# Kernel tuning notes

Measured on AMD Instinct MI355X. Metric: run time of the kernel, lower is better.

The kernel has to match this reference:

```python
"""One inference step (DEPTH layers) of a hybrid autoregressive decoder.

Each layer: RMSNorm -> ONE combined input projection whose columns are partitioned into two
parallel head groups reading the same normalised input:
  group A: stick-breaking attention (SB_HEADS heads, strictly causal, no positional encoding,
           swept in 128-query blocks), beta = sigmoid(q.k/sqrt(d) + c_h) with a learned
           per-head logit offset c_h, per-head RMSNorm on its output
  group B: gated DeltaNet (GDN_HEADS heads, causal depthwise conv width 4 + SiLU on q/k/v,
           L2-normalised q/k, per-head decay g = -exp(A_log) * softplus(a + dt_bias),
           beta = sigmoid(b), chunked WY form, gated per-head RMSNorm output)
concatenated over head groups -> ONE output projection -> residual add;
RMSNorm -> gated MLP whose gate branch passes a causal depthwise conv (width 3) before SiLU
-> residual add; Gemma-3n style per-layer input embedding: (p[i] @ W_p) * sigmoid(RMSNorm(h) @ W_g)
added to the residual; final RMSNorm.

Inputs
  x_prompt (BATCH, SEQ, D_MODEL), x_sample (DEC_BATCH, DEC_SEQ, D_MODEL)
  cache_sb_k, cache_sb_v (DEPTH, N_POOL, PAGE_SIZE, SB_HEADS, HEAD_DIM)   paged K/V pool
  page_table (DEC_BATCH, N_PAGES) int32, N_PAGES = PAST_LEN // PAGE_SIZE
  state_gdn_conv (DEPTH, DEC_BATCH, GDN_CONV-1, GDN_CONV_CH)   last pre-conv q/k/v rows
  state_gdn_rec  (DEPTH, DEC_BATCH, GDN_HEADS, HEAD_DIM, HEAD_DIM)   delta-rule state (k x v)
  state_ffn_conv (DEPTH, DEC_BATCH, FFN_CONV-1, D_FF)   last up-projected gate rows
  p_prompt (DEPTH, BATCH, SEQ, PLE_DIM), p_sample (DEPTH, DEC_BATCH, DEC_SEQ, PLE_DIM)
  weights stacked over DEPTH (final_norm unstacked)
Returns the tuple
  (y_prompt (BATCH, SEQ, D_MODEL), y_sample (DEC_BATCH, DEC_SEQ, D_MODEL),
   sb_k_prompt, sb_v_prompt (DEPTH, BATCH, SEQ, SB_HEADS, HEAD_DIM),
   gdn_conv_prompt (DEPTH, BATCH, GDN_CONV-1, GDN_CONV_CH),
   gdn_rec_prompt (DEPTH, BATCH, GDN_HEADS, HEAD_DIM, HEAD_DIM),
   ffn_conv_prompt (DEPTH, BATCH, FFN_CONV-1, D_FF),
   sb_k_sample, sb_v_sample (DEPTH, DEC_BATCH, DEC_SEQ, SB_HEADS, HEAD_DIM),
   gdn_conv_sample (DEPTH, DEC_BATCH, GDN_CONV-1, GDN_CONV_CH),
   gdn_rec_sample (DEPTH, DEC_BATCH, GDN_HEADS, HEAD_DIM, HEAD_DIM),
   ffn_conv_sample (DEPTH, DEC_BATCH, FFN_CONV-1, D_FF))
"""
import jax, jax.numpy as jnp
from jax import lax
import numpy as np

D_MODEL = 2048
BATCH = 2
SEQ = 4096
DEPTH = 1
DEC_BATCH = 8
DEC_SEQ = 1
PAST_LEN = 16384
PAGE_SIZE = 128

HEAD_DIM = 128
N_MIX_HEADS = D_MODEL // HEAD_DIM
SB_HEADS = N_MIX_HEADS // 2
GDN_HEADS = N_MIX_HEADS - SB_HEADS
SB_WIDTH = SB_HEADS * HEAD_DIM
GDN_WIDTH = GDN_HEADS * HEAD_DIM
MIX_WIDTH = SB_WIDTH + GDN_WIDTH
SB_BLOCK = 128
SB_SCALE = HEAD_DIM ** -0.5
SB_LOGIT_BIAS_INIT = -8.0
GDN_CONV = 4
GDN_CONV_CH = 3 * GDN_WIDTH
GDN_CHUNK = 64
D_FF = ((8 * D_MODEL // 3 + 127) // 128) * 128
FFN_CONV = 3
PLE_DIM = 256
EPS = 1e-6

O_SB_Q = 0
O_SB_K = O_SB_Q + SB_WIDTH
O_SB_V = O_SB_K + SB_WIDTH
O_GDN_QKV = O_SB_V + SB_WIDTH
O_GDN_Z = O_GDN_QKV + GDN_CONV_CH
O_GDN_A = O_GDN_Z + GDN_WIDTH
O_GDN_B = O_GDN_A + GDN_HEADS
IN_COLS = O_GDN_B + GDN_HEADS


def rms_norm(x, w):
    x32 = x.astype(jnp.float32)
    y = x32 * lax.rsqrt(jnp.mean(x32 * x32, axis=-1, keepdims=True) + EPS)
    return (y * w.astype(jnp.float32)).astype(x.dtype)


def l2_normalize(x):
    return x * lax.rsqrt(jnp.sum(x * x, axis=-1, keepdims=True) + 1e-6)


def causal_dwconv(xh, w):
    width = w.shape[0]
    t = xh.shape[1] - (width - 1)
    y = xh[:, 0:t] * w[0]
    for j in range(1, width):
        y = y + xh[:, j:j + t] * w[j]
    return y.astype(xh.dtype)


def sb_block(q_blk, k, v, logit_bias, q_start):
    tq, tk = q_blk.shape[1], k.shape[1]
    z = (jnp.einsum('bqhd,bkhd->bhqk', q_blk, k).astype(jnp.float32) * SB_SCALE
         + logit_bias.astype(jnp.float32)[None, :, None, None])
    qpos = q_start + jnp.arange(tq)
    kpos = jnp.arange(tk)
    valid = kpos[None, :] < qpos[:, None]
    log_beta = jax.nn.log_sigmoid(z)
    log_1m_beta = jnp.where(valid, log_beta - z, 0.0)
    between = lax.cumsum(log_1m_beta, axis=3, reverse=True) - log_1m_beta
    a = jnp.where(valid, jnp.exp(log_beta + between), 0.0)
    return jnp.einsum('bhqk,bkhd->bqhd', a.astype(v.dtype), v)


def sb_attention(q, k, v, logit_bias, q_offset):
    tq, tk = q.shape[1], k.shape[1]
    outs = []
    for start in range(0, tq, SB_BLOCK):
        stop = min(start + SB_BLOCK, tq)
        kend = min(tk, q_offset + stop)
        outs.append(sb_block(q[:, start:stop], k[:, :kend], v[:, :kend], logit_bias,
                             q_offset + start))
    return jnp.concatenate(outs, axis=1)


def to_chunks(x):
    b, tp, h = x.shape[:3]
    x = x.reshape((b, tp // GDN_CHUNK, GDN_CHUNK, h) + x.shape[3:])
    return jnp.moveaxis(x, (1, 3), (0, 2))


def gdn_chunked(q, k, v, g, beta, s0):
    b, t, h, dv = v.shape
    pad = (-t) % GDN_CHUNK
    if pad:
        padt = lambda a: jnp.pad(a, [(0, 0), (0, pad)] + [(0, 0)] * (a.ndim - 2))
        q, k, v, g, beta = padt(q), padt(k), padt(v), padt(g), padt(beta)
    q, k, v, g, beta = to_chunks(q), to_chunks(k), to_chunks(v), to_chunks(g), to_chunks(beta)
    gc = jnp.cumsum(g, axis=-1)
    kb = k * beta[..., None]
    vb = v * beta[..., None]
    idx = jnp.arange(GDN_CHUNK)
    tri = idx[:, None] >= idx[None, :]
    strict = idx[:, None] > idx[None, :]
    diff = gc[..., :, None] - gc[..., None, :]
    decay = jnp.where(tri, jnp.exp(jnp.where(tri, diff, 0.0)), 0.0)
    low = jnp.where(strict, jnp.einsum('nbhcd,nbhsd->nbhcs', kb, k) * decay, 0.0)
    unit_low = low + jnp.eye(GDN_CHUNK, dtype=low.dtype)
    rhs = jnp.concatenate([vb, kb * jnp.exp(gc)[..., None]], axis=-1)
    sol = lax.linalg.triangular_solve(unit_low, rhs, left_side=True, lower=True,
                                      unit_diagonal=True)
    u, w = sol[..., :dv], sol[..., dv:]
    qk = jnp.einsum('nbhcd,nbhsd->nbhcs', q, k) * decay

    def step(s, inp):
        q_i, k_i, u_i, w_i, qk_i, gc_i = inp
        v_new = u_i - jnp.einsum('bhcd,bhde->bhce', w_i, s)
        o_i = (jnp.einsum('bhcd,bhde->bhce', q_i * jnp.exp(gc_i)[..., None], s)
               + jnp.einsum('bhcs,bhse->bhce', qk_i, v_new))
        g_last = gc_i[..., -1:]
        s = (s * jnp.exp(g_last)[..., None]
             + jnp.einsum('bhcd,bhce->bhde', k_i * jnp.exp(g_last - gc_i)[..., None], v_new))
        return s, o_i

    s_final, o = lax.scan(step, s0, (q, k, u, w, qk, gc))
    o = jnp.moveaxis(o, (0, 2), (1, 3)).reshape(b, -1, h, dv)[:, :t]
    return o, s_final


def layer_forward(x, p, k_past, v_past, gdn_conv_hist, gdn_s0, ffn_conv_hist, q_offset,
                  attn_norm, w_in, sb_logit_bias, sb_out_norm, gdn_conv_w, gdn_a_log,
                  gdn_dt_bias, gdn_out_norm, w_out, ffn_norm, w_ffn_gate, w_ffn_up,
                  ffn_conv_w, w_ffn_down, ple_norm, w_ple_gate, w_ple_proj):
    b, t, _ = x.shape
    f32 = jnp.float32
    a = rms_norm(x, attn_norm)
    proj = a @ w_in

    sb_q = proj[..., O_SB_Q:O_SB_Q + SB_WIDTH].reshape(b, t, SB_HEADS, HEAD_DIM)
    sb_k = proj[..., O_SB_K:O_SB_K + SB_WIDTH].reshape(b, t, SB_HEADS, HEAD_DIM)
    sb_v = proj[..., O_SB_V:O_SB_V + SB_WIDTH].reshape(b, t, SB_HEADS, HEAD_DIM)
    if k_past is None:
        k_all, v_all = sb_k, sb_v
    else:
        k_all = jnp.concatenate([k_past.astype(sb_k.dtype), sb_k], axis=1)
        v_all = jnp.concatenate([v_past.astype(sb_v.dtype), sb_v], axis=1)
    o_sb = rms_norm(sb_attention(sb_q, k_all, v_all, sb_logit_bias, q_offset), sb_out_norm)

    conv_in = proj[..., O_GDN_QKV:O_GDN_QKV + GDN_CONV_CH]
    hist = jnp.concatenate([gdn_conv_hist.astype(conv_in.dtype), conv_in], axis=1)
    new_gdn_conv = hist[:, hist.shape[1] - (GDN_CONV - 1):]
    c = jax.nn.silu(causal_dwconv(hist, gdn_conv_w).astype(f32))
    gq = c[..., 0:GDN_WIDTH].reshape(b, t, GDN_HEADS, HEAD_DIM)
    gk = c[..., GDN_WIDTH:2 * GDN_WIDTH].reshape(b, t, GDN_HEADS, HEAD_DIM)
    gv = c[..., 2 * GDN_WIDTH:3 * GDN_WIDTH].reshape(b, t, GDN_HEADS, HEAD_DIM)
    gq = l2_normalize(gq) * (HEAD_DIM ** -0.5)
    gk = l2_normalize(gk)
    a_in = proj[..., O_GDN_A:O_GDN_A + GDN_HEADS].astype(f32)
    g = -jnp.exp(gdn_a_log.astype(f32)) * jax.nn.softplus(a_in + gdn_dt_bias.astype(f32))
    beta = jax.nn.sigmoid(proj[..., O_GDN_B:O_GDN_B + GDN_HEADS].astype(f32))
    o_gdn, s_new = gdn_chunked(gq, gk, gv, g, beta, gdn_s0.astype(f32))
    z = proj[..., O_GDN_Z:O_GDN_Z + GDN_WIDTH].reshape(b, t, GDN_HEADS, HEAD_DIM).astype(f32)
    o_gdn = rms_norm(o_gdn, gdn_out_norm) * jax.nn.silu(z)

    mix = jnp.concatenate([o_sb.reshape(b, t, SB_WIDTH).astype(x.dtype),
                           o_gdn.reshape(b, t, GDN_WIDTH).astype(x.dtype)], axis=-1)
    h = x + mix @ w_out

    f = rms_norm(h, ffn_norm)
    gate_pre = f @ w_ffn_gate
    ghist = jnp.concatenate([ffn_conv_hist.astype(gate_pre.dtype), gate_pre], axis=1)
    new_ffn_conv = ghist[:, ghist.shape[1] - (FFN_CONV - 1):]
    gate = causal_dwconv(ghist, ffn_conv_w)
    h = h + (jax.nn.silu(gate) * (f @ w_ffn_up)) @ w_ffn_down

    ple_gate = jax.nn.sigmoid(rms_norm(h, ple_norm) @ w_ple_gate)
    h = h + (p @ w_ple_proj) * ple_gate
    return h, sb_k, sb_v, new_gdn_conv, s_new.astype(gdn_s0.dtype), new_ffn_conv


def setup_inputs(seed: int = 0) -> dict:
    key = jax.random.key(seed)
    ks = jax.random.split(key, 32)
    f32 = jnp.float32
    n_pages = PAST_LEN // PAGE_SIZE
    n_pool = (DEC_BATCH * n_pages * 5) // 4

    def nrm(k, shape, scale=1.0):
        return jax.random.normal(k, shape, f32) * scale

    def gain(k, shape):
        return 1.0 + 0.01 * jax.random.normal(k, shape, f32)

    page_table = jax.random.permutation(ks[0], n_pool)[:DEC_BATCH * n_pages]
    page_table = page_table.reshape(DEC_BATCH, n_pages).astype(jnp.int32)
    dt = jnp.exp(jax.random.uniform(ks[1], (DEPTH, GDN_HEADS), f32,
                                    float(np.log(1e-3)), float(np.log(1e-1))))
    gdn_dt_bias = dt + jnp.log(-jnp.expm1(-dt))
    gdn_a_log = jnp.log(jax.random.uniform(ks[2], (DEPTH, GDN_HEADS), f32, 1.0, 16.0))
    return {
        'x_prompt': nrm(ks[3], (BATCH, SEQ, D_MODEL)),
        'x_sample': nrm(ks[4], (DEC_BATCH, DEC_SEQ, D_MODEL)),
        'cache_sb_k': nrm(ks[5], (DEPTH, n_pool, PAGE_SIZE, SB_HEADS, HEAD_DIM)),
        'cache_sb_v': nrm(ks[6], (DEPTH, n_pool, PAGE_SIZE, SB_HEADS, HEAD_DIM)),
        'page_table': page_table,
        'state_gdn_conv': nrm(ks[7], (DEPTH, DEC_BATCH, GDN_CONV - 1, GDN_CONV_CH)),
        'state_gdn_rec': nrm(ks[8], (DEPTH, DEC_BATCH, GDN_HEADS, HEAD_DIM, HEAD_DIM), 0.1),
        'state_ffn_conv': nrm(ks[9], (DEPTH, DEC_BATCH, FFN_CONV - 1, D_FF)),
        'p_prompt': nrm(ks[10], (DEPTH, BATCH, SEQ, PLE_DIM)),
        'p_sample': nrm(ks[11], (DEPTH, DEC_BATCH, DEC_SEQ, PLE_DIM)),
        'attn_norm': gain(ks[12], (DEPTH, D_MODEL)),
        'w_in': nrm(ks[13], (DEPTH, D_MODEL, IN_COLS), D_MODEL ** -0.5),
        'sb_logit_bias': SB_LOGIT_BIAS_INIT + 0.1 * jax.random.normal(ks[27], (DEPTH, SB_HEADS), f32),
        'sb_out_norm': gain(ks[14], (DEPTH, HEAD_DIM)),
        'gdn_conv_w': nrm(ks[15], (DEPTH, GDN_CONV, GDN_CONV_CH), GDN_CONV ** -0.5),
        'gdn_a_log': gdn_a_log,
        'gdn_dt_bias': gdn_dt_bias,
        'gdn_out_norm': gain(ks[16], (DEPTH, HEAD_DIM)),
        'w_out': nrm(ks[17], (DEPTH, MIX_WIDTH, D_MODEL), MIX_WIDTH ** -0.5),
        'ffn_norm': gain(ks[18], (DEPTH, D_MODEL)),
        'w_ffn_gate': nrm(ks[19], (DEPTH, D_MODEL, D_FF), D_MODEL ** -0.5),
        'w_ffn_up': nrm(ks[20], (DEPTH, D_MODEL, D_FF), D_MODEL ** -0.5),
        'ffn_conv_w': nrm(ks[21], (DEPTH, FFN_CONV, D_FF), FFN_CONV ** -0.5),
        'w_ffn_down': nrm(ks[22], (DEPTH, D_FF, D_MODEL), D_FF ** -0.5),
        'ple_norm': gain(ks[23], (DEPTH, D_MODEL)),
        'w_ple_gate': nrm(ks[24], (DEPTH, D_MODEL, D_MODEL), D_MODEL ** -0.5),
        'w_ple_proj': nrm(ks[25], (DEPTH, PLE_DIM, D_MODEL), PLE_DIM ** -0.5),
        'final_norm': gain(ks[26], (D_MODEL,)),
    }


def reference(x_prompt, x_sample, cache_sb_k, cache_sb_v, page_table, state_gdn_conv,
              state_gdn_rec, state_ffn_conv, p_prompt, p_sample, attn_norm, w_in,
              sb_logit_bias, sb_out_norm, gdn_conv_w, gdn_a_log, gdn_dt_bias, gdn_out_norm,
              w_out, ffn_norm, w_ffn_gate, w_ffn_up, ffn_conv_w, w_ffn_down, ple_norm,
              w_ple_gate, w_ple_proj, final_norm):
    bp = x_prompt.shape[0]
    bs = x_sample.shape[0]
    past_len = page_table.shape[1] * cache_sb_k.shape[2]
    hp, hs = x_prompt, x_sample
    out_p = ([], [], [], [], [])
    out_s = ([], [], [], [], [])
    for i in range(DEPTH):
        lw = (attn_norm[i], w_in[i], sb_logit_bias[i], sb_out_norm[i], gdn_conv_w[i],
              gdn_a_log[i], gdn_dt_bias[i], gdn_out_norm[i], w_out[i], ffn_norm[i],
              w_ffn_gate[i], w_ffn_up[i], ffn_conv_w[i], w_ffn_down[i], ple_norm[i],
              w_ple_gate[i], w_ple_proj[i])
        hp, *st_p = layer_forward(
            hp, p_prompt[i], None, None,
            jnp.zeros((bp, GDN_CONV - 1, GDN_CONV_CH), hp.dtype),
            jnp.zeros((bp, GDN_HEADS, HEAD_DIM, HEAD_DIM), hp.dtype),
            jnp.zeros((bp, FFN_CONV - 1, D_FF), hp.dtype), 0, *lw)
        for lst, s in zip(out_p, st_p):
            lst.append(s)
        k_past = cache_sb_k[i][page_table].reshape(bs, past_len, SB_HEADS, HEAD_DIM)
        v_past = cache_sb_v[i][page_table].reshape(bs, past_len, SB_HEADS, HEAD_DIM)
        hs, *st_s = layer_forward(
            hs, p_sample[i], k_past, v_past, state_gdn_conv[i], state_gdn_rec[i],
            state_ffn_conv[i], past_len, *lw)
        for lst, s in zip(out_s, st_s):
            lst.append(s)
    y_prompt = rms_norm(hp, final_norm)
    y_sample = rms_norm(hs, final_norm)
    sb_k_p, sb_v_p, gdn_conv_p, gdn_rec_p, ffn_conv_p = [jnp.stack(l, axis=0) for l in out_p]
    sb_k_s, sb_v_s, gdn_conv_s, gdn_rec_s, ffn_conv_s = [jnp.stack(l, axis=0) for l in out_s]
    return (y_prompt, y_sample, sb_k_p, sb_v_p, gdn_conv_p, gdn_rec_p, ffn_conv_p,
            sb_k_s, sb_v_s, gdn_conv_s, gdn_rec_s, ffn_conv_s)
```

## Files before the change

kernel.hip:

```cpp
#include <hip/hip_runtime.h>
#include <cstdio>
#include <cstdint>

#ifndef MK_N_LAUNCHES
#define MK_N_LAUNCHES 1
#endif

namespace pg8 {
#define PG8_LAS __attribute__((address_space(3)))
typedef unsigned short bf16_t;
typedef short bf16x8 __attribute__((ext_vector_type(8)));
typedef float f32x4 __attribute__((ext_vector_type(4)));
typedef unsigned u32x4 __attribute__((ext_vector_type(4)));
constexpr int BM = 256, BK = 64, HALF = 128, HTB = HALF * BK * 2  , STAGE_BYTES = 8 * HTB, NXCD = 8, WGM = 8;

__host__ __device__ __forceinline__ int lds_byte(int r, int c) { const int st = (r >> 4) * 2 + (c >> 5), rr = r & 15, cc = c & 31, ob = rr * 64 + cc * 2; return st * 1024 + (ob ^ (((ob >> 9) & 1) << 5)); }
__host__ __device__ __forceinline__ void stage_rc(int b, int& R, int& C) { const int st = b / 1024, sb = b % 1024, swz = sb ^ (((sb >> 9) & 1) << 5); R = (st >> 1) * 16 + swz / 64; C = (st & 1) * 32 + (swz % 64) / 2; }
__host__ __device__ __forceinline__ int perm32(int rho) { const int n = rho >> 4, i = rho & 15; return 8 * (i >> 2) + 4 * n + (i & 3); }

struct Unit { int pm, pn; };
struct Gemm { const bf16_t* A; const bf16_t* Bt; int M, N, K; };

struct StaticOrder {
    int nM, nN, nwg, G, c;
    __host__ __device__ void init(int M, int N, int G_, int c_) { nM = M / BM; nN = N / BM; nwg = nM * nN; G = G_; c = c_; }
    __host__ __device__ bool next(int i, Unit& u) const {
        const long L = (long)i * G + c; if (L >= nwg) return false;
        int wgid = (int)L; { const int q = nwg / NXCD, r = nwg % NXCD, xcd = wgid % NXCD, off = wgid / NXCD; wgid = (xcd < r ? xcd * (q + 1) : r * (q + 1) + (xcd - r) * q) + off; }
        const int nig = WGM * nN, gid = wgid / nig, fm = gid * WGM, gsz = (nM - fm) < WGM ? (nM - fm) : WGM;
        u.pm = fm + ((wgid % nig) % gsz); u.pn = (wgid % nig) / gsz; return true;
    }
    __device__ __forceinline__ void a_ready(const Unit&) const {}
    __device__ __forceinline__ void done(const Unit&) const {}
};

__device__ __forceinline__ unsigned cvt_pk_bf16(float lo, float hi) { unsigned r; asm volatile("v_cvt_pk_bf16_f32 %0, %1, %2" : "=v"(r) : "v"(lo), "v"(hi)); return r; }
template <class Epi, class Sched, bool ALIGN_EPI = false, bool SP2 = false>
__device__ __forceinline__ void gemm_phase(PG8_LAS unsigned char* lds, const Gemm g, const Sched& S, const Epi& E) {
    const int tid = threadIdx.x, wid = __builtin_amdgcn_readfirstlane(tid >> 6), lane = tid & 63, wr = wid >> 2, wc = wid & 3, fr = lane & 15, fq = lane >> 4;
    const int K = g.K, nt = K / BK;
    unsigned voffA[2], voffB[2];
#pragma unroll
    for (int i = 0; i < 2; ++i) { int R, C; stage_rc(tid * 16 + i * 8192, R, C); const int Rb = Epi::PERM ? ((R & ~31) + perm32(R & 31)) : R;
        voffA[i] = (unsigned)(R * K + C) * 2u; voffB[i] = (unsigned)(Rb * K + C) * 2u; }
    const size_t kstep = (size_t)(BK * 2);
    const size_t hstep = (size_t)HALF * K * 2;
    const size_t tstep = 2 * hstep;
    const unsigned ldsw = (unsigned)wid * 1024u;
    const int aoff = lds_byte(wr * 64 + fr, fq * 8), boff = lds_byte(wc * 32 + fr, fq * 8);
#define PG8_SA(b, h) (((b) * 2 + (h)) * HTB)
#define PG8_SB(b, h) ((4 + (b) * 2 + (h)) * HTB)
#define PG8_STAGE(bufoff, gbase, voff) do { _Pragma("unroll") for (int _i = 0; _i < 2; ++_i) \
        __builtin_amdgcn_global_load_lds((const unsigned*)((const char*)(gbase) + (voff)[_i]), (PG8_LAS unsigned*)(lds + (bufoff) + ldsw + _i * 8192), 16, 0, 0); } while (0)
#define PG8_LDA(dst, b, h) do { _Pragma("unroll") for (int m = 0; m < 4; ++m) _Pragma("unroll") for (int k = 0; k < 2; ++k) dst[m][k] = *(const PG8_LAS bf16x8*)(lds + PG8_SA(b, h) + aoff + m * 2048 + k * 1024); } while (0)
#define PG8_LDB(dst, b, h) do { _Pragma("unroll") for (int n = 0; n < 2; ++n) _Pragma("unroll") for (int k = 0; k < 2; ++k) dst[n][k] = *(const PG8_LAS bf16x8*)(lds + PG8_SB(b, h) + boff + n * 2048 + k * 1024); } while (0)
#define PG8_MMA(ai, bj, At, Bt) do { __builtin_amdgcn_s_setprio(1); _Pragma("unroll") for (int m = 0; m < 4; ++m) _Pragma("unroll") for (int n = 0; n < 2; ++n) _Pragma("unroll") for (int k = 0; k < 2; ++k) \
        acc[ai][bj][m][n] = __builtin_amdgcn_mfma_f32_16x16x32_bf16(Bt[n][k], At[m][k], acc[ai][bj][m][n], 0, 0, 0); __builtin_amdgcn_s_setprio(0); } while (0)
#define PG8_WAIT_V(n) asm volatile("s_waitcnt vmcnt(" #n ")" ::: "memory")
#define PG8_WAIT_L(n) asm volatile("s_waitcnt lgkmcnt(" #n ")" ::: "memory")
#define PG8_BAR __builtin_amdgcn_s_barrier()
#define PG8_SCHED __builtin_amdgcn_sched_barrier(0)
    Unit cur, nxt; int ui = 0;
    if (!S.next(0, cur)) return;
    f32x4 acc[2][2][4][2];
#pragma unroll
    for (int a = 0; a < 2; ++a)
#pragma unroll
        for (int b = 0; b < 2; ++b)
#pragma unroll
            for (int m = 0; m < 4; ++m)
#pragma unroll
                for (int n = 0; n < 2; ++n) acc[a][b][m][n] = (f32x4){0.f, 0.f, 0.f, 0.f};
    bf16x8 At[4][2], B0[2][2], B1[2][2];
    const char* cA = (const char*)g.A + (size_t)cur.pm * tstep; const char* cB = (const char*)g.Bt + (size_t)cur.pn * tstep;
    S.a_ready(cur);
    if constexpr (SP2) {
        PG8_STAGE(PG8_SB(0, 0), cB, voffB); PG8_STAGE(PG8_SB(0, 1), cB + hstep, voffB); PG8_STAGE(PG8_SA(0, 0), cA, voffA); PG8_STAGE(PG8_SA(0, 1), cA + hstep, voffA);
        if (wr == 1) PG8_BAR;
        PG8_WAIT_V(2); PG8_BAR;
        PG8_STAGE(PG8_SB(1, 0), cB + kstep, voffB); PG8_STAGE(PG8_SA(1, 0), cA + kstep, voffA); PG8_STAGE(PG8_SB(1, 1), cB + hstep + kstep, voffB);
        PG8_WAIT_V(6); PG8_BAR;
    } else {
        PG8_STAGE(PG8_SB(0, 0), cB, voffB); PG8_STAGE(PG8_SA(0, 0), cA, voffA); PG8_STAGE(PG8_SB(0, 1), cB + hstep, voffB); PG8_STAGE(PG8_SA(0, 1), cA + hstep, voffA);
        if (wr == 1) PG8_BAR;
        PG8_WAIT_V(4); PG8_BAR;
        PG8_STAGE(PG8_SB(1, 0), cB + kstep, voffB); PG8_STAGE(PG8_SA(1, 0), cA + kstep, voffA); PG8_STAGE(PG8_SB(1, 1), cB + hstep + kstep, voffB);
        PG8_WAIT_V(6); PG8_BAR;
    }
    for (;;) {
        const bool has_next = S.next(ui + 1, nxt);
        const char* nA = has_next ? (const char*)g.A + (size_t)nxt.pm * tstep : cA; const char* nB = has_next ? (const char*)g.Bt + (size_t)nxt.pn * tstep : cB;
        for (int t = 0; t < nt; t += 2) {
            const bool last = (t == nt - 2);
            const char* a1 = cA + (size_t)(t + 1) * kstep;
            const char* a2 = last ? nA : cA + (size_t)(t + 2) * kstep; const char* b2 = last ? nB : cB + (size_t)(t + 2) * kstep;
            const char* a3 = a2 + kstep; const char* b3 = b2 + kstep;
            if (last && has_next) S.a_ready(nxt);
            if constexpr (SP2) {
            PG8_LDB(B0, 0, 0); PG8_LDB(B1, 0, 1); PG8_SCHED; PG8_LDA(At, 0, 0); PG8_STAGE(PG8_SA(1, 1), a1 + hstep, voffA);
            PG8_WAIT_V(8); PG8_WAIT_L(0); PG8_BAR; PG8_MMA(0, 0, At, B0); PG8_MMA(0, 1, At, B1); PG8_BAR; PG8_SCHED;
            PG8_LDA(At, 0, 1); PG8_STAGE(PG8_SB(0, 0), b2, voffB); PG8_STAGE(PG8_SB(0, 1), b2 + hstep, voffB); PG8_STAGE(PG8_SA(0, 0), a2, voffA);
            PG8_WAIT_V(8); PG8_WAIT_L(0); PG8_BAR; PG8_MMA(1, 0, At, B0); PG8_MMA(1, 1, At, B1); PG8_BAR; PG8_SCHED;
            PG8_LDB(B0, 1, 0); PG8_LDB(B1, 1, 1); PG8_SCHED; PG8_LDA(At, 1, 0); PG8_STAGE(PG8_SA(0, 1), a2 + hstep, voffA);
            PG8_WAIT_V(8); PG8_WAIT_L(0); PG8_BAR; PG8_MMA(0, 0, At, B0); PG8_MMA(0, 1, At, B1); PG8_BAR; PG8_SCHED;
            PG8_LDA(At, 1, 1); PG8_STAGE(PG8_SB(1, 0), b3, voffB); PG8_STAGE(PG8_SB(1, 1), b3 + hstep, voffB); PG8_STAGE(PG8_SA(1, 0), a3, voffA);
            PG8_WAIT_V(8); PG8_WAIT_L(0); PG8_BAR; PG8_MMA(1, 0, At, B0); PG8_MMA(1, 1, At, B1); PG8_BAR; PG8_SCHED;
            } else {
            PG8_LDB(B0, 0, 0); PG8_SCHED; PG8_LDA(At, 0, 0); PG8_STAGE(PG8_SA(1, 1), a1 + hstep, voffA);
            PG8_WAIT_L(8); PG8_BAR; PG8_WAIT_L(0); PG8_MMA(0, 0, At, B0); PG8_BAR; PG8_SCHED;
            PG8_LDB(B1, 0, 1); PG8_STAGE(PG8_SB(0, 0), b2, voffB);
            PG8_BAR; PG8_WAIT_L(0); PG8_MMA(0, 1, At, B1); PG8_BAR;
            PG8_LDA(At, 0, 1); PG8_STAGE(PG8_SA(0, 0), a2, voffA);
            PG8_BAR; PG8_WAIT_L(0); PG8_MMA(1, 0, At, B0); PG8_BAR; PG8_SCHED;
            PG8_STAGE(PG8_SB(0, 1), b2 + hstep, voffB);
            PG8_WAIT_V(6); PG8_BAR; PG8_MMA(1, 1, At, B1); PG8_BAR;
            PG8_LDB(B0, 1, 0); PG8_SCHED; PG8_LDA(At, 1, 0); PG8_STAGE(PG8_SA(0, 1), a2 + hstep, voffA);
            PG8_WAIT_L(8); PG8_BAR; PG8_WAIT_L(0); PG8_MMA(0, 0, At, B0); PG8_BAR; PG8_SCHED;
            PG8_LDB(B1, 1, 1); PG8_STAGE(PG8_SB(1, 0), b3, voffB);
            PG8_BAR; PG8_WAIT_L(0); PG8_MMA(0, 1, At, B1); PG8_BAR;
            PG8_LDA(At, 1, 1); PG8_STAGE(PG8_SA(1, 0), a3, voffA);
            PG8_BAR; PG8_WAIT_L(0); PG8_MMA(1, 0, At, B0); PG8_BAR; PG8_SCHED;
            PG8_STAGE(PG8_SB(1, 1), b3 + hstep, voffB);
            PG8_WAIT_V(6); PG8_BAR; PG8_MMA(1, 1, At, B1); PG8_BAR;
            }
        }
        if constexpr (ALIGN_EPI) { if (wr == 0) PG8_BAR; }
        if constexpr (!Epi::AFTER_DRAIN) { E(acc, cur, wr, wc, fr, fq); S.done(cur); }
        if (!has_next) break;
#pragma unroll
        for (int a = 0; a < 2; ++a)
#pragma unroll
            for (int b = 0; b < 2; ++b)
#pragma unroll
                for (int m = 0; m < 4; ++m)
#pragma unroll
                    for (int n = 0; n < 2; ++n) acc[a][b][m][n] = (f32x4){0.f, 0.f, 0.f, 0.f};
        cur = nxt; cA = nA; cB = nB; ++ui;
        if constexpr (ALIGN_EPI) { if (wr == 1) PG8_BAR; }
    }
    PG8_WAIT_V(0);
    if constexpr (!ALIGN_EPI) { if (wr == 0) PG8_BAR; }
    PG8_BAR;
    if constexpr (Epi::AFTER_DRAIN) { E.fused(acc, cur, wr, wc, fr, fq, lds, wid, lane); S.done(cur); }
#undef PG8_SA
#undef PG8_SB
#undef PG8_STAGE
#undef PG8_LDA
#undef PG8_LDB
#undef PG8_MMA
#undef PG8_WAIT_V
#undef PG8_WAIT_L
#undef PG8_BAR
#undef PG8_SCHED
}
}

constexpr int D = 2048, T = 4096, NB = 2, M = NB * T;
constexpr int MS = 8;
constexpr int HD = 128, NH = 8, SBW = NH * HD, GW = NH * HD;
constexpr int CONVCH = 3 * GW;
constexpr int IN_COLS = 7184, NPROJ_PAD = 7424;
constexpr int DFF = 5504, NGU = 2 * DFF;
constexpr int PLE = 256;
constexpr int PAST = 16384, PAGE = 128, NPAGES = PAST / PAGE, NPOOL = 1280;
constexpr float EPS = 1e-6f;
constexpr float SB_SCALE = 0.08838834764831845f;
constexpr int O_SB_K = 1024, O_SB_V = 2048, O_GQKV = 3072, O_GZ = 6144, O_GA = 7168, O_GB = 7176;

constexpr size_t OUT_Y = 0;
constexpr size_t OUT_YS = OUT_Y + (size_t)M * D;
constexpr size_t OUT_K = OUT_YS + (size_t)MS * D;
constexpr size_t OUT_V = OUT_K + (size_t)M * SBW;
constexpr size_t OUT_GCONV = OUT_V + (size_t)M * SBW;
constexpr size_t OUT_GREC = OUT_GCONV + (size_t)NB * 3 * CONVCH;
constexpr size_t OUT_FCONV = OUT_GREC + (size_t)NB * NH * HD * HD;
constexpr size_t OUT_KS = OUT_FCONV + (size_t)NB * 2 * DFF;
constexpr size_t OUT_VS = OUT_KS + (size_t)MS * SBW;
constexpr size_t OUT_GCONVS = OUT_VS + (size_t)MS * SBW;
constexpr size_t OUT_GRECS = OUT_GCONVS + (size_t)MS * 3 * CONVCH;
constexpr size_t OUT_FCONVS = OUT_GRECS + (size_t)MS * NH * HD * HD;
constexpr size_t OUT_END = OUT_FCONVS + (size_t)MS * 2 * DFF;

namespace pg8 {
__device__ __forceinline__ float silu_f(float x) { return x / (1.0f + __expf(-x)); }
__device__ __forceinline__ float sigmoid_f(float x) { return 1.0f / (1.0f + __expf(-x)); }
__device__ __forceinline__ float softplus_f(float x) { return fmaxf(x, 0.f) + log1pf(__expf(-fabsf(x))); }
typedef unsigned u32x2 __attribute__((ext_vector_type(2)));

struct EpiProj {
    static constexpr bool PERM = true, AFTER_DRAIN = false;
    bf16_t *Qb, *Kb, *Vb, *CIN, *Zb; float *outK, *outV, *outGconv; float *G, *BETA; const float *a_log, *dt_bias;
    __device__ __forceinline__ void operator()(const f32x4 (&acc)[2][2][4][2], const Unit& u, int wr, int wc, int fr, int fq) const {
        const int reg = u.pn >> 2;
#pragma unroll
        for (int ai = 0; ai < 2; ++ai)
#pragma unroll
            for (int m = 0; m < 4; ++m) {
                const int r = u.pm * BM + ai * HALF + wr * 64 + m * 16 + fr;
#pragma unroll
                for (int bj = 0; bj < 2; ++bj) {
                    const int c8 = u.pn * BM + bj * HALF + wc * 32 + 8 * fq;
                    const f32x4 v0 = acc[ai][bj][m][0], v1 = acc[ai][bj][m][1];
                    u32x4 w; w.x = cvt_pk_bf16(v0[0], v0[1]); w.y = cvt_pk_bf16(v0[2], v0[3]); w.z = cvt_pk_bf16(v1[0], v1[1]); w.w = cvt_pk_bf16(v1[2], v1[3]);
                    if (reg == 0) { *(u32x4*)(Qb + (size_t)r * SBW + c8) = w; }
                    else if (reg == 1) { const int c = c8 - O_SB_K; *(u32x4*)(Kb + (size_t)r * SBW + c) = w; float* o = outK + (size_t)r * SBW + c; *(f32x4*)o = v0; *(f32x4*)(o + 4) = v1; }
                    else if (reg == 2) { const int c = c8 - O_SB_V; *(u32x4*)(Vb + (size_t)r * SBW + c) = w; float* o = outV + (size_t)r * SBW + c; *(f32x4*)o = v0; *(f32x4*)(o + 4) = v1; }
                    else if (reg < 6) { const int c = c8 - O_GQKV; *(u32x4*)(CIN + (size_t)r * CONVCH + c) = w;
                        const int t = r & (T - 1); if (t >= T - 3) { float* o = outGconv + ((size_t)(r >> 12) * 3 + (t - (T - 3))) * CONVCH + c; *(f32x4*)o = v0; *(f32x4*)(o + 4) = v1; } }
                    else if (reg == 6) { const int c = c8 - O_GZ; *(u32x4*)(Zb + (size_t)r * GW + c) = w; }
                    else if (bj == 0 && wc == 0 && fq < 2 && u.pn == 28) {
                        float x[8] = {v0[0], v0[1], v0[2], v0[3], v1[0], v1[1], v1[2], v1[3]}; float y[8];
#pragma unroll
                        for (int h = 0; h < 8; ++h) y[h] = (fq == 0) ? -__expf(a_log[h]) * softplus_f(x[h] + dt_bias[h]) : sigmoid_f(x[h]);
                        float* o = (fq == 0 ? G : BETA) + (size_t)r * NH; *(f32x4*)o = (f32x4){y[0], y[1], y[2], y[3]}; *(f32x4*)(o + 4) = (f32x4){y[4], y[5], y[6], y[7]};
                    }
                }
            }
    }
};

struct EpiF32 {
    static constexpr bool PERM = false, AFTER_DRAIN = false;
    float* C; int ldc;
    __device__ __forceinline__ void operator()(const f32x4 (&acc)[2][2][4][2], const Unit& u, int wr, int wc, int fr, int fq) const {
        const int row0 = u.pm * BM + wr * 64 + fr, col0 = u.pn * BM + wc * 32 + 4 * fq;
#pragma unroll
        for (int ai = 0; ai < 2; ++ai)
#pragma unroll
            for (int m = 0; m < 4; ++m) { float* rowp = C + (size_t)(row0 + ai * HALF + m * 16) * ldc + col0;
#pragma unroll
                for (int bj = 0; bj < 2; ++bj)
#pragma unroll
                    for (int n = 0; n < 2; ++n) *(f32x4*)(rowp + bj * HALF + n * 16) = acc[ai][bj][m][n]; }
    }
};

struct EpiResid {
    static constexpr bool PERM = false, AFTER_DRAIN = false;
    const float* base; float* Hf; bf16_t* Hb; float* sumsq; int ldc;
    __device__ __forceinline__ void operator()(const f32x4 (&acc)[2][2][4][2], const Unit& u, int wr, int wc, int fr, int fq) const {
        const int row0 = u.pm * BM + wr * 64 + fr, col0 = u.pn * BM + wc * 32 + 4 * fq;
#pragma unroll
        for (int ai = 0; ai < 2; ++ai)
#pragma unroll
            for (int m = 0; m < 4; ++m) { const int r = row0 + ai * HALF + m * 16; const size_t off = (size_t)r * ldc + col0; float ss = 0.f;
#pragma unroll
                for (int bj = 0; bj < 2; ++bj)
#pragma unroll
                    for (int n = 0; n < 2; ++n) { const f32x4 b = *(const f32x4*)(base + off + bj * HALF + n * 16); const f32x4 h = b + acc[ai][bj][m][n];
                        *(f32x4*)(Hf + off + bj * HALF + n * 16) = h; u32x2 w; w.x = cvt_pk_bf16(h[0], h[1]); w.y = cvt_pk_bf16(h[2], h[3]); *(u32x2*)(Hb + off + bj * HALF + n * 16) = w;
                        ss += (h[0] * h[0] + h[1] * h[1]) + (h[2] * h[2] + h[3] * h[3]); }
                ss += __shfl_xor(ss, 16); ss += __shfl_xor(ss, 32);
                if (fq == 0) unsafeAtomicAdd(sumsq + r, ss); }
    }
};

struct EpiGateUp {
    static constexpr bool PERM = true, AFTER_DRAIN = false;
    const float* sumsq; const float* convw; bf16_t* ACT; float* TAIL; float* FIXG; float* FIXU; float* outFconv; PG8_LAS float* halo;
    __device__ __forceinline__ void operator()(const f32x4 (&acc)[2][2][4][2], const Unit& u, int wr, int wc, int fr, int fq) const {
        const int lane = fr + 16 * fq;
        const int cg = u.pn * HALF + wc * 32 + 8 * fq;
        float w0[8], w1[8], w2[8];
#pragma unroll
        for (int j = 0; j < 8; ++j) { w0[j] = convw[cg + j]; w1[j] = convw[DFF + cg + j]; w2[j] = convw[2 * DFF + cg + j]; }
        float gp[2][4][8], up[2][4][8];
#pragma unroll
        for (int ai = 0; ai < 2; ++ai)
#pragma unroll
            for (int m = 0; m < 4; ++m) { const int r = u.pm * BM + ai * HALF + wr * 64 + m * 16 + fr; const float rs = rsqrtf(sumsq[r] * (1.0f / D) + EPS);
#pragma unroll
                for (int n = 0; n < 2; ++n)
#pragma unroll
                    for (int j = 0; j < 4; ++j) { gp[ai][m][4 * n + j] = acc[ai][0][m][n][j] * rs; up[ai][m][4 * n + j] = acc[ai][1][m][n][j] * rs; } }
        if (fr >= 14) {
#pragma unroll
            for (int ai = 0; ai < 2; ++ai) { PG8_LAS float* hp = halo + ((wc * 4 + (2 * ai + wr)) * 2 + (fr - 14)) * 32 + 8 * fq;
                *(PG8_LAS f32x4*)hp = (f32x4){gp[ai][3][0], gp[ai][3][1], gp[ai][3][2], gp[ai][3][3]}; *(PG8_LAS f32x4*)(hp + 4) = (f32x4){gp[ai][3][4], gp[ai][3][5], gp[ai][3][6], gp[ai][3][7]}; }
        }
        asm volatile("s_waitcnt lgkmcnt(0)" ::: "memory"); __builtin_amdgcn_s_barrier(); asm volatile("" ::: "memory");
        const int src1 = (lane & 48) | ((fr - 1) & 15), src2 = (lane & 48) | ((fr - 2) & 15);
#pragma unroll
        for (int ai = 0; ai < 2; ++ai) {
            const int B = 2 * ai + wr;
            float h62[8], h63[8];
            if (B > 0) { const PG8_LAS float* hp = halo + ((wc * 4 + (B - 1)) * 2) * 32 + 8 * fq;
                const f32x4 a0 = *(const PG8_LAS f32x4*)hp, a1 = *(const PG8_LAS f32x4*)(hp + 4), b0 = *(const PG8_LAS f32x4*)(hp + 32), b1 = *(const PG8_LAS f32x4*)(hp + 36);
#pragma unroll
                for (int j = 0; j < 4; ++j) { h62[j] = a0[j]; h62[4 + j] = a1[j]; h63[j] = b0[j]; h63[4 + j] = b1[j]; } }
            else {
#pragma unroll
                for (int j = 0; j < 8; ++j) { h62[j] = 0.f; h63[j] = 0.f; } }
            float ps1[8], ps2[8];
#pragma unroll
            for (int j = 0; j < 8; ++j) { ps1[j] = h63[j]; ps2[j] = (fr == 0) ? h62[j] : h63[j]; }
#pragma unroll
            for (int m = 0; m < 4; ++m) {
                const int r = u.pm * BM + ai * HALF + wr * 64 + m * 16 + fr;
                float gate[8], a[8];
#pragma unroll
                for (int j = 0; j < 8; ++j) {
                    const float s1 = __shfl(gp[ai][m][j], src1), s2 = __shfl(gp[ai][m][j], src2);
                    const float p1 = (fr >= 1) ? s1 : ps1[j], p2 = (fr >= 2) ? s2 : ps2[j];
                    ps1[j] = s1; ps2[j] = s2;
                    gate[j] = w0[j] * p2 + w1[j] * p1 + w2[j] * gp[ai][m][j];
                    a[j] = silu_f(gate[j]) * up[ai][m][j];
                }
                u32x4 w; w.x = cvt_pk_bf16(a[0], a[1]); w.y = cvt_pk_bf16(a[2], a[3]); w.z = cvt_pk_bf16(a[4], a[5]); w.w = cvt_pk_bf16(a[6], a[7]);
                *(u32x4*)(ACT + (size_t)r * DFF + cg) = w;
                if (B == 0 && m == 0 && fr < 2 && (u.pm & 15) != 0) {
                    float* fg = FIXG + ((size_t)u.pm * 2 + fr) * DFF + cg; float* fu = FIXU + ((size_t)u.pm * 2 + fr) * DFF + cg;
                    *(f32x4*)fg = (f32x4){gate[0], gate[1], gate[2], gate[3]}; *(f32x4*)(fg + 4) = (f32x4){gate[4], gate[5], gate[6], gate[7]};
                    *(f32x4*)fu = (f32x4){up[ai][m][0], up[ai][m][1], up[ai][m][2], up[ai][m][3]}; *(f32x4*)(fu + 4) = (f32x4){up[ai][m][4], up[ai][m][5], up[ai][m][6], up[ai][m][7]};
                }
                if (B == 3 && m == 3 && fr >= 14) {
                    float* tp = TAIL + ((size_t)u.pm * 2 + (fr - 14)) * DFF + cg;
                    *(f32x4*)tp = (f32x4){gp[ai][m][0], gp[ai][m][1], gp[ai][m][2], gp[ai][m][3]}; *(f32x4*)(tp + 4) = (f32x4){gp[ai][m][4], gp[ai][m][5], gp[ai][m][6], gp[ai][m][7]};
                    if ((u.pm & 15) == 15) { float* op = outFconv + ((size_t)(u.pm >> 4) * 2 + (fr - 14)) * DFF + cg;
                        *(f32x4*)op = (f32x4){gp[ai][m][0], gp[ai][m][1], gp[ai][m][2], gp[ai][m][3]}; *(f32x4*)(op + 4) = (f32x4){gp[ai][m][4], gp[ai][m][5], gp[ai][m][6], gp[ai][m][7]}; }
                }
            }
        }
    }
};

struct EpiPle {
    static constexpr bool PERM = false, AFTER_DRAIN = false;
    const float* H2; const float* PP; const float* sumsq2; float* H3; float* sumsq3; int ldc;
    __device__ __forceinline__ void operator()(const f32x4 (&acc)[2][2][4][2], const Unit& u, int wr, int wc, int fr, int fq) const {
        const int row0 = u.pm * BM + wr * 64 + fr, col0 = u.pn * BM + wc * 32 + 4 * fq;
#pragma unroll
        for (int ai = 0; ai < 2; ++ai)
#pragma unroll
            for (int m = 0; m < 4; ++m) { const int r = row0 + ai * HALF + m * 16; const size_t off = (size_t)r * ldc + col0; float ss = 0.f;
                const float rs = rsqrtf(sumsq2[r] * (1.0f / D) + EPS);
#pragma unroll
                for (int bj = 0; bj < 2; ++bj)
#pragma unroll
                    for (int n = 0; n < 2; ++n) { const f32x4 b = *(const f32x4*)(H2 + off + bj * HALF + n * 16), p = *(const f32x4*)(PP + off + bj * HALF + n * 16); const f32x4 a = acc[ai][bj][m][n]; f32x4 h;
#pragma unroll
                        for (int j = 0; j < 4; ++j) h[j] = b[j] + p[j] * sigmoid_f(a[j] * rs);
                        *(f32x4*)(H3 + off + bj * HALF + n * 16) = h; ss += (h[0] * h[0] + h[1] * h[1]) + (h[2] * h[2] + h[3] * h[3]); }
                ss += __shfl_xor(ss, 16); ss += __shfl_xor(ss, 32);
                if (fq == 0) unsafeAtomicAdd(sumsq3 + r, ss); }
    }
};
}

constexpr size_t MiB = 1u << 20;
constexpr size_t WS_CTL = 0, CTL_ZERO_BYTES = 1 * MiB;
constexpr int CW_QUEUE = 1024;
constexpr int CW_BAR = 4096;
constexpr int CW_SUMSQ1 = 32768, CW_SUMSQ2 = CW_SUMSQ1 + M, CW_SUMSQ3 = CW_SUMSQ2 + M;
static_assert((CW_SUMSQ3 + M) * 4 <= (int)CTL_ZERO_BYTES, "ctl");
constexpr size_t WS_WIN = 2 * MiB;
constexpr size_t WS_WOUT = WS_WIN + (size_t)NPROJ_PAD * D * 2;
constexpr size_t WS_WGU = WS_WOUT + (size_t)D * D * 2;
constexpr size_t WS_WDN = WS_WGU + (size_t)NGU * D * 2;
constexpr size_t WS_WPG = WS_WDN + (size_t)D * DFF * 2;
constexpr size_t WS_WPP = WS_WPG + (size_t)D * D * 2;
constexpr size_t WS_XN = WS_WPP + (size_t)D * PLE * 2;
constexpr size_t WS_PB = WS_XN + (size_t)M * D * 2;
constexpr size_t WS_Q = WS_PB + (size_t)M * PLE * 2;
constexpr size_t WS_K = WS_Q + (size_t)M * SBW * 2;
constexpr size_t WS_V = WS_K + (size_t)M * SBW * 2;
constexpr size_t WS_CIN = WS_V + (size_t)M * SBW * 2;
constexpr size_t WS_Z = WS_CIN + (size_t)M * CONVCH * 2;
constexpr size_t WS_G = WS_Z + (size_t)M * GW * 2;
constexpr size_t WS_BETA = WS_G + (size_t)M * NH * 4;
constexpr size_t WS_GQ = WS_BETA + (size_t)M * NH * 4;
constexpr size_t WS_GK = WS_GQ + (size_t)M * GW * 4;
constexpr size_t WS_GV = WS_GK + (size_t)M * GW * 4;
constexpr size_t WS_GO = WS_GV + (size_t)M * GW * 4;
constexpr size_t WS_MIX = WS_GO + (size_t)M * GW * 4;
constexpr size_t WS_H1 = WS_MIX + (size_t)M * D * 2;
constexpr size_t WS_H1B = WS_H1 + (size_t)M * D * 4;
constexpr size_t WS_ACT = WS_H1B + (size_t)M * D * 2;
constexpr size_t WS_TAIL = WS_ACT + (size_t)M * DFF * 2;
constexpr size_t WS_FIXG = WS_TAIL + (size_t)32 * 2 * DFF * 4;
constexpr size_t WS_FIXU = WS_FIXG + (size_t)32 * 2 * DFF * 4;
constexpr size_t WS_H2 = WS_FIXU + (size_t)32 * 2 * DFF * 4;
constexpr size_t WS_H2B = WS_H2 + (size_t)M * D * 4;
constexpr size_t WS_PP = WS_H2B + (size_t)M * D * 2;
constexpr size_t WS_S = WS_PP + (size_t)M * D * 4;
constexpr size_t S_A = 0;
constexpr size_t S_PROJ = S_A + MS * D;
constexpr size_t S_GQ = S_PROJ + MS * IN_COLS;
constexpr size_t S_GK = S_GQ + MS * GW;
constexpr size_t S_GV = S_GK + MS * GW;
constexpr size_t S_G = S_GV + MS * GW;
constexpr size_t S_BETA = S_G + 64;
constexpr size_t S_GO = S_BETA + 64;
constexpr size_t S_PART = S_GO + MS * GW;
constexpr int DSEG = 32, DPART = 132;
constexpr size_t S_MIX = S_PART + (size_t)MS * NH * DSEG * DPART;
constexpr size_t S_H1 = S_MIX + MS * D;
constexpr size_t S_GP = S_H1 + MS * D;
constexpr size_t S_UP = S_GP + MS * DFF;
constexpr size_t S_ACT = S_UP + MS * DFF;
constexpr size_t S_H2 = S_ACT + MS * DFF;
constexpr size_t S_PG = S_H2 + MS * D;
constexpr size_t S_PP = S_PG + MS * D;
constexpr size_t S_END = S_PP + MS * D;
constexpr size_t WS_GREC = ((WS_S + S_END * 4 + 4095) / 4096) * 4096;
constexpr size_t WS_GEG = WS_GREC + (size_t)16 * 64 * 73728;
constexpr size_t WS_DUMMY = WS_GEG + 16 * 64 * 4;
constexpr size_t WS_END = WS_DUMMY + (size_t)M * 4;

constexpr int RING_OFF = 0, RING_BYTES = 131072;
constexpr int HALO_OFF = RING_BYTES;
constexpr int LDSCTL_OFF = RING_BYTES + 8192, MISC_OFF = LDSCTL_OFF + 320;
constexpr int LDS_BYTES = 147456;
constexpr int NWAVES = 8;

#define GAS __attribute__((address_space(1)))
#define LAS __attribute__((address_space(3)))
typedef unsigned short bf16;
typedef unsigned v4u __attribute__((ext_vector_type(4)));
typedef unsigned v2u __attribute__((ext_vector_type(2)));
typedef float f32x4 __attribute__((ext_vector_type(4)));
typedef float f32x2 __attribute__((ext_vector_type(2)));
typedef GAS unsigned gu32;
typedef short bf16x8 __attribute__((ext_vector_type(8)));
typedef short s16x4 __attribute__((ext_vector_type(4)));
typedef float f32x16 __attribute__((ext_vector_type(16)));
typedef __bf16 bf16x2_t __attribute__((ext_vector_type(2)));
__device__ __forceinline__ unsigned cvt2bf(float lo, float hi) { const f32x2 v = {lo, hi}; return __builtin_bit_cast(unsigned, __builtin_convertvector(v, bf16x2_t)); }
#define RLX_AGENT __ATOMIC_RELAXED, __HIP_MEMORY_SCOPE_AGENT
#define LDS_WAIT() asm volatile("s_waitcnt lgkmcnt(0)" ::: "memory")
#define VM_WAIT() asm volatile("s_waitcnt vmcnt(0)" ::: "memory")
__device__ __forceinline__ unsigned f2bf(float f) { unsigned u = __builtin_bit_cast(unsigned, f); return (u + 0x7fffu + ((u >> 16) & 1u)) >> 16; }
__device__ __forceinline__ unsigned pk2(float lo, float hi) { return f2bf(lo) | (f2bf(hi) << 16); }
__device__ __forceinline__ float bf_lo(unsigned w) { return __builtin_bit_cast(float, w << 16); }
__device__ __forceinline__ float bf_hi(unsigned w) { return __builtin_bit_cast(float, w & 0xffff0000u); }
__device__ __forceinline__ float bf2f(bf16 b) { return __builtin_bit_cast(float, (unsigned)b << 16); }
using pg8::silu_f; using pg8::sigmoid_f; using pg8::softplus_f;

#define XB_TMO      128
#define XB_XCNT(j)  (256  + 64 * (j))
#define XB_XSUB(j)  (1280 + 64 * (j))
#define XB_XGEN(j)  (2304 + 64 * (j))
#define XB_TOP      3328
#define XB_TOPGEN   3392
#define XCD_BAR_WORDS 3456
#define XB_SPIN_CAP (1u << 18)
__device__ __forceinline__ unsigned xb_ld(unsigned* p)              { return __hip_atomic_load(p, __ATOMIC_RELAXED, __HIP_MEMORY_SCOPE_AGENT); }
__device__ __forceinline__ unsigned xb_add(unsigned* p, unsigned v) { return __hip_atomic_fetch_add(p, v, __ATOMIC_RELAXED, __HIP_MEMORY_SCOPE_AGENT); }
__device__ __forceinline__ unsigned xb_xcc_id() { return (unsigned)__builtin_amdgcn_s_getreg((3 << 11) | 20) & 0xFu; }
#define XB_SPIN(cond, bar) do { unsigned _sp = 0; while (cond) { __builtin_amdgcn_s_sleep(1); \
    if ((++_sp & 255u) == 0u) { if (xb_ld(&(bar)[XB_TMO])) break; if (_sp > XB_SPIN_CAP) { atomicAdd(&(bar)[XB_TMO], 1u); break; } } } } while (0)
struct XcdBarrier { unsigned* bar; unsigned x; volatile LAS unsigned* st; };
__device__ __forceinline__ XcdBarrier xcd_barrier_post(unsigned* bar, volatile LAS unsigned* st) {
    XcdBarrier b; b.bar = bar; b.x = xb_xcc_id(); b.st = st;
    if (threadIdx.x == 0) (void)xb_add(&bar[XB_XCNT(b.x)], 1u);
    return b;
}
__device__ __forceinline__ void xcd_barrier_complete(unsigned* bar, unsigned x, unsigned& nloc, unsigned& nx) {
    const unsigned G = gridDim.x * gridDim.y * gridDim.z;
    unsigned sum, cnt, mine, sp = 0u;
    for (;;) {
        sum = 0u; cnt = 0u; mine = 0u;
#pragma unroll
        for (unsigned j = 0; j < 16; ++j) { const unsigned c = xb_ld(&bar[XB_XCNT(j)]); sum += c; cnt += (c > 0u) ? 1u : 0u; mine = (j == x) ? c : mine; }
        if (sum == G) break;
        __builtin_amdgcn_s_sleep(1);
        if ((++sp & 255u) == 0u) { if (xb_ld(&bar[XB_TMO])) break; if (sp > XB_SPIN_CAP) { atomicAdd(&bar[XB_TMO], 1u); break; } }
    }
    nloc = mine > 0u ? mine : 1u; nx = cnt > 0u ? cnt : 1u;
}
__device__ __forceinline__ void xcd_barrier(const XcdBarrier& b) {
    asm volatile("s_waitcnt vmcnt(0)" ::: "memory");
    __syncthreads();
    if (threadIdx.x == 0) {
        unsigned* bar = b.bar;
        __builtin_amdgcn_s_waitcnt(0);
        unsigned nloc = b.st[0], nx = b.st[1];
        if (nloc == 0u) { xcd_barrier_complete(bar, b.x, nloc, nx); b.st[0] = nloc; b.st[1] = nx; }
        const unsigned old = xb_add(&bar[XB_XSUB(b.x)], 1u);
        const unsigned gen = old / nloc;
        if (old + 1u == (gen + 1u) * nloc) {
            __builtin_amdgcn_fence(__ATOMIC_RELEASE, "agent");
            asm volatile("s_waitcnt vmcnt(0)" ::: "memory");
            const unsigned og = xb_add(&bar[XB_TOP], 1u);
            const unsigned tg = og / nx;
            if (og + 1u == (tg + 1u) * nx) xb_add(&bar[XB_TOPGEN], 1u);
            else XB_SPIN(xb_ld(&bar[XB_TOPGEN]) == tg, bar);
            __builtin_amdgcn_fence(__ATOMIC_ACQUIRE, "agent");
            xb_add(&bar[XB_XGEN(b.x)], 1u);
            asm volatile("s_waitcnt vmcnt(0)" ::: "memory");
        } else {
            XB_SPIN(xb_ld(&bar[XB_XGEN(b.x)]) == gen, bar);
            __builtin_amdgcn_fence(__ATOMIC_ACQUIRE, "agent");
            asm volatile("s_waitcnt vmcnt(0)" ::: "memory");
        }
    }
    __syncthreads();
}

struct Frame {
    LAS unsigned char* lds;
    volatile LAS unsigned* MISC;
    unsigned* ctl;
    int tid, lane, wave, G, bid;
    const float* in[28];
    float* out;
    unsigned char* ws;
};
#define WSP(T_, off) ((T_*)(F.ws + (off)))
#define SSP(off) ((float*)(F.ws + WS_S) + (off))

__device__ __forceinline__ float wave_sum(float v) {
#pragma unroll
    for (int o = 1; o < 64; o <<= 1) v += __shfl_xor(v, o);
    return v;
}

__device__ __forceinline__ void p0_transpose_item(const float* W, int ldw, int nvalid, int K, bf16* WT, int drow, int k0, int n0, const float* kscale, LAS float* scr, int lane) {
    const int n4 = (lane & 15) * 4, kq = lane >> 4;
    const bool nv = (n0 + n4) < nvalid;
#pragma unroll 8
    for (int i = 0; i < 16; ++i) { const int kk = 4 * i + kq;
        f32x4 v = nv ? *(const f32x4*)(W + (size_t)(k0 + kk) * ldw + n0 + n4) : (f32x4){0.f, 0.f, 0.f, 0.f};
        if (kscale) v = v * kscale[k0 + kk];
        LAS float* d = scr + kk * 65 + n4; d[0] = v.x; d[1] = v.y; d[2] = v.z; d[3] = v.w; }
    LDS_WAIT(); asm volatile("" ::: "memory");
    const int c = lane & 7;
#pragma unroll
    for (int j = 0; j < 8; ++j) { const int n = (lane >> 3) + 8 * j; const LAS float* s = scr + (8 * c) * 65 + n;
        v4u o; o.x = pk2(s[0 * 65], s[1 * 65]); o.y = pk2(s[2 * 65], s[3 * 65]); o.z = pk2(s[4 * 65], s[5 * 65]); o.w = pk2(s[6 * 65], s[7 * 65]);
        *(v4u*)(WT + (size_t)(drow + n) * K + k0 + 8 * c) = o; }
    LDS_WAIT(); asm volatile("" ::: "memory");
}
__device__ __forceinline__ void rms_row(const float* xrow, const float* w, bf16* ob, float* of, int lane) {
    const f32x4* xr = (const f32x4*)xrow + lane; const f32x4* wr_ = (const f32x4*)w + lane;
    f32x4 v[8]; float s = 0.f;
#pragma unroll
    for (int j = 0; j < 8; ++j) { v[j] = xr[64 * j]; s += (v[j].x * v[j].x + v[j].y * v[j].y) + (v[j].z * v[j].z + v[j].w * v[j].w); }
    const float rstd = rsqrtf(wave_sum(s) * (1.f / D) + EPS);
#pragma unroll
    for (int j = 0; j < 8; ++j) { const f32x4 g = wr_[64 * j]; const f32x4 y = v[j] * rstd * g;
        if (ob) ((unsigned long long*)ob)[lane + 64 * j] = (unsigned long long)pk2(y.x, y.y) | ((unsigned long long)pk2(y.z, y.w) << 32);
        if (of) ((f32x4*)of)[lane + 64 * j] = y; }
}

__device__ __forceinline__ void p0_prologue(Frame& F) {
    LAS float* scr = (LAS float*)(F.lds + RING_OFF + F.wave * 16640);
    const int gw = F.bid * NWAVES + F.wave, NGW = F.G * NWAVES;
    const float* w_in = F.in[11]; const float* w_out = F.in[18]; const float* w_g = F.in[20]; const float* w_u = F.in[21]; const float* w_d = F.in[23]; const float* w_pg = F.in[25]; const float* w_pp = F.in[26];
    const float* ffn_norm = F.in[19]; const float* ple_norm = F.in[24];
    bf16* Win = WSP(bf16, WS_WIN); bf16* Wout = WSP(bf16, WS_WOUT); bf16* Wgu = WSP(bf16, WS_WGU); bf16* Wdn = WSP(bf16, WS_WDN); bf16* Wpg = WSP(bf16, WS_WPG); bf16* Wpp = WSP(bf16, WS_WPP);
    constexpr int NB_IN = 113;
    constexpr int I_IN = (D / 64) * NB_IN;
    constexpr int I_OUT = (D / 64) * (D / 64);
    constexpr int I_G = (D / 64) * (DFF / 64), I_U = I_G;
    constexpr int I_D = (DFF / 64) * (D / 64);
    constexpr int I_PG = I_OUT;
    constexpr int I_PP = (PLE / 64) * (D / 64);
    constexpr int NITEMS = I_IN + I_OUT + I_G + I_U + I_D + I_PG + I_PP;
    for (int it = gw; it < NITEMS; it += NGW) {
        int r = it;
        if (r < I_IN) { const int kb = r / NB_IN, nb = r % NB_IN; p0_transpose_item(w_in, IN_COLS, IN_COLS, D, Win, 64 * nb, 64 * kb, 64 * nb, nullptr, scr, F.lane); continue; } r -= I_IN;
        if (r < I_OUT) { const int kb = r / (D / 64), nb = r % (D / 64); p0_transpose_item(w_out, D, D, D, Wout, 64 * nb, 64 * kb, 64 * nb, nullptr, scr, F.lane); continue; } r -= I_OUT;
        if (r < I_G) { const int kb = r / (DFF / 64), nb = r % (DFF / 64); const int n0 = 64 * nb; p0_transpose_item(w_g, DFF, DFF, D, Wgu, 256 * (n0 >> 7) + (n0 & 127), 64 * kb, n0, ffn_norm, scr, F.lane); continue; } r -= I_G;
        if (r < I_U) { const int kb = r / (DFF / 64), nb = r % (DFF / 64); const int n0 = 64 * nb; p0_transpose_item(w_u, DFF, DFF, D, Wgu, 256 * (n0 >> 7) + 128 + (n0 & 127), 64 * kb, n0, ffn_norm, scr, F.lane); continue; } r -= I_U;
        if (r < I_D) { const int kb = r / (D / 64), nb = r % (D / 64); p0_transpose_item(w_d, D, D, DFF, Wdn, 64 * nb, 64 * kb, 64 * nb, nullptr, scr, F.lane); continue; } r -= I_D;
        if (r < I_PG) { const int kb = r / (D / 64), nb = r % (D / 64); p0_transpose_item(w_pg, D, D, D, Wpg, 64 * nb, 64 * kb, 64 * nb, ple_norm, scr, F.lane); continue; } r -= I_PG;
        { const int kb = r / (D / 64), nb = r % (D / 64); p0_transpose_item(w_pp, D, D, PLE, Wpp, 64 * nb, 64 * kb, 64 * nb, nullptr, scr, F.lane); }
    }
    { const size_t z0 = (size_t)7232 * D * 2, z1 = (size_t)NPROJ_PAD * D * 2; v4u* p = (v4u*)((unsigned char*)Win + z0); const size_t n16 = (z1 - z0) / 16;
      for (size_t i = (size_t)F.bid * 512 + F.tid; i < n16; i += (size_t)F.G * 512) p[i] = (v4u){0u, 0u, 0u, 0u}; }
    bf16* XN = WSP(bf16, WS_XN);
    for (int m = gw; m < M; m += NGW) rms_row(F.in[0] + (size_t)m * D, F.in[10], XN + (size_t)m * D, nullptr, F.lane);
    if (gw < MS) rms_row(F.in[1] + (size_t)gw * D, F.in[10], nullptr, SSP(S_A) + (size_t)gw * D, F.lane);
    { const f32x4* p = (const f32x4*)F.in[8]; v2u* o = (v2u*)WSP(bf16, WS_PB); const size_t n4 = (size_t)M * PLE / 4;
      for (size_t i = (size_t)F.bid * 512 + F.tid; i < n4; i += (size_t)F.G * 512) { const f32x4 v = p[i]; o[i] = (v2u){pk2(v.x, v.y), pk2(v.z, v.w)}; } }
}

template <class Epi>
__device__ __forceinline__ void sample_gemm(Frame& F, const float* A, int K, bool norm, const bf16* Wt, int ntiles, const Epi& E) {
    const int first = F.G - 1 - F.bid;
    if (first >= ntiles) return;
    LAS bf16* As = (LAS bf16*)(F.lds);
    LAS float* Red = (LAS float*)(F.lds + 98304);
    LAS float* Rs = (LAS float*)(F.lds + 98304 + 8192);
    const int lane = F.lane, r32 = lane & 31, hh = lane >> 5;
    __syncthreads();
    if (norm) { float s = 0.f; for (int k = lane; k < K; k += 64) { const float v = A[(size_t)F.wave * K + k]; s += v * v; } s = wave_sum(s); if (lane == 0) Rs[F.wave] = rsqrtf(s / (float)K + EPS); }
    else if (lane == 0) Rs[F.wave] = 1.f;
    __syncthreads();
    { const float rs = Rs[F.wave]; for (int k = 2 * lane; k < K; k += 128) { const f32x2 v = *(const f32x2*)(A + (size_t)F.wave * K + k); *(LAS unsigned*)(As + F.wave * K + k) = cvt2bf(v.x * rs, v.y * rs); } }
    __syncthreads();
    const int ksteps = K / 128;
    for (int tl = first; tl < ntiles; tl += F.G) {
        f32x16 acc;
#pragma unroll
        for (int i = 0; i < 16; ++i) acc[i] = 0.f;
        const bf16* wp = Wt + (size_t)(32 * tl + r32) * K + F.wave * (K / 8) + 8 * hh;
        const LAS bf16* ap = As + (r32 & 7) * K + F.wave * (K / 8) + 8 * hh;
#pragma unroll 4
        for (int ks = 0; ks < ksteps; ++ks) {
            const bf16x8 bfr = *(const bf16x8*)(wp + 16 * ks);
            bf16x8 af = *(const LAS bf16x8*)(ap + 16 * ks);
            if (r32 >= 8) af = (bf16x8){0, 0, 0, 0, 0, 0, 0, 0};
            acc = __builtin_amdgcn_mfma_f32_32x32x16_bf16(af, bfr, acc, 0, 0, 0);
        }
        __syncthreads();
#pragma unroll
        for (int i = 0; i < 4; ++i) Red[(F.wave * 8 + 4 * hh + i) * 32 + r32] = acc[i];
        __syncthreads();
        if (F.tid < 256) { const int r = F.tid >> 5, c = F.tid & 31; float s = 0.f;
#pragma unroll
            for (int w = 0; w < 8; ++w) s += Red[(w * 8 + r) * 32 + c];
            E(r, 32 * tl + c, s); }
    }
    __syncthreads();
}
struct SEpiStore { float* O; int ld; int nmax; __device__ __forceinline__ void operator()(int r, int n, float v) const { if (n < nmax) O[(size_t)r * ld + n] = v; } };
struct SEpiAdd { const float* B; float* O; int ld; __device__ __forceinline__ void operator()(int r, int n, float v) const { O[(size_t)r * ld + n] = B[(size_t)r * ld + n] + v; } };
struct SEpiGateUp { float* GP; float* UP; __device__ __forceinline__ void operator()(int r, int n, float v) const { const int j = n >> 8, w = n & 255; if (w < 128) GP[(size_t)r * DFF + 128 * j + w] = v; else UP[(size_t)r * DFF + 128 * j + (w - 128)] = v; } };

__device__ __forceinline__ void gdn_prep_prompt(Frame& F) {
    const int gw = F.bid * NWAVES + F.wave, NGW = F.G * NWAVES;
    const bf16* CIN = WSP(bf16, WS_CIN); const float* cw = F.in[14];
    float* GQ = WSP(float, WS_GQ); float* GK = WSP(float, WS_GK); float* GV = WSP(float, WS_GV);
    for (int it = gw; it < M * NH; it += NGW) {
        const int row = it >> 3, h = it & 7, t = row & (T - 1);
#pragma unroll
        for (int seg = 0; seg < 3; ++seg) {
            const int ch = seg * GW + h * HD + 2 * F.lane;
            float a0 = 0.f, a1 = 0.f;
#pragma unroll
            for (int j = 0; j < 4; ++j) { const int tt = t - 3 + j; if (tt >= 0) { const unsigned w = *(const unsigned*)(CIN + (size_t)(row - 3 + j) * CONVCH + ch); a0 += bf_lo(w) * cw[j * CONVCH + ch]; a1 += bf_hi(w) * cw[j * CONVCH + ch + 1]; } }
            a0 = silu_f(a0); a1 = silu_f(a1);
            float* dst = (seg == 0 ? GQ : seg == 1 ? GK : GV) + (size_t)row * GW + h * HD + 2 * F.lane;
            if (seg < 2) { const float ss = wave_sum(a0 * a0 + a1 * a1); float sc = rsqrtf(ss + 1e-6f); if (seg == 0) sc *= SB_SCALE; a0 *= sc; a1 *= sc; }
            *(f32x2*)dst = (f32x2){a0, a1};
        }
    }
}
__device__ __forceinline__ void gdn_prep_sample(Frame& F) {
    if (F.bid != 0) return;
    const float* PR = SSP(S_PROJ); const float* hist = F.in[5]; const float* cw = F.in[14];
    for (int i = F.tid; i < MS * SBW; i += 512) { const int b = i >> 10, c = i & 1023; F.out[OUT_KS + i] = PR[(size_t)b * IN_COLS + O_SB_K + c]; F.out[OUT_VS + i] = PR[(size_t)b * IN_COLS + O_SB_V + c]; }
    for (int i = F.tid; i < MS * 3 * CONVCH; i += 512) { const int b = i / (3 * CONVCH), rr = (i / CONVCH) % 3, c = i % CONVCH;
        F.out[OUT_GCONVS + i] = (rr < 2) ? hist[((size_t)b * 3 + rr + 1) * CONVCH + c] : PR[(size_t)b * IN_COLS + O_GQKV + c]; }
    if (F.tid < 64) { const int b = F.tid >> 3, h = F.tid & 7; SSP(S_G)[F.tid] = -__expf(F.in[15][h]) * softplus_f(PR[(size_t)b * IN_COLS + O_GA + h] + F.in[16][h]); SSP(S_BETA)[F.tid] = sigmoid_f(PR[(size_t)b * IN_COLS + O_GB + h]); }
    const int b = F.wave;
    for (int h = 0; h < NH; ++h)
#pragma unroll
        for (int seg = 0; seg < 3; ++seg) {
            const int ch = seg * GW + h * HD + 2 * F.lane; float a[2];
#pragma unroll
            for (int e = 0; e < 2; ++e) { float s = 0.f;
#pragma unroll
                for (int j = 0; j < 3; ++j) s += hist[((size_t)b * 3 + j) * CONVCH + ch + e] * cw[j * CONVCH + ch + e];
                s += PR[(size_t)b * IN_COLS + O_GQKV + ch + e] * cw[3 * CONVCH + ch + e]; a[e] = silu_f(s); }
            float* dst = SSP(seg == 0 ? S_GQ : seg == 1 ? S_GK : S_GV) + (size_t)b * GW + h * HD + 2 * F.lane;
            if (seg < 2) { const float ss = wave_sum(a[0] * a[0] + a[1] * a[1]); float sc = rsqrtf(ss + 1e-6f); if (seg == 0) sc *= SB_SCALE; a[0] *= sc; a[1] *= sc; }
            dst[0] = a[0]; dst[1] = a[1];
        }
}

template <bool PIPE>
__device__ __forceinline__ void gdn_recur_wave(const float* GQ, const float* GK, const float* GV, const float* Gg, const float* Gb, int ld, int gld, size_t row0, int ntok, int h, int slice,
                                               const float* S0, float* Sout, float* GO, int lane) {
    const int e = 4 * slice + (lane >> 4), d0 = 8 * (lane & 15);
    float S[8];
#pragma unroll
    for (int i = 0; i < 8; ++i) S[i] = S0 ? S0[(size_t)(d0 + i) * HD + e] : 0.f;
    constexpr int NT = PIPE ? 4 : 1;
    f32x4 ck0[NT], ck1[NT], cq0[NT], cq1[NT]; float cv[NT], cg[NT], cb[NT];
#define GDN_LOAD(dk0, dk1, dq0, dq1, dv, dg, db, tb) do { _Pragma("unroll") for (int i_ = 0; i_ < NT; ++i_) { const size_t row_ = row0 + (tb) + i_; \
        dk0[i_] = *(const f32x4*)(GK + row_ * ld + h * HD + d0); dk1[i_] = *(const f32x4*)(GK + row_ * ld + h * HD + d0 + 4); \
        dq0[i_] = *(const f32x4*)(GQ + row_ * ld + h * HD + d0); dq1[i_] = *(const f32x4*)(GQ + row_ * ld + h * HD + d0 + 4); \
        dv[i_] = GV[row_ * ld + h * HD + e]; dg[i_] = Gg[row_ * gld + h]; db[i_] = Gb[row_ * gld + h]; } } while (0)
    GDN_LOAD(ck0, ck1, cq0, cq1, cv, cg, cb, 0);
    for (int t = 0; t < ntok; t += NT) {
        f32x4 nk0[NT], nk1[NT], nq0[NT], nq1[NT]; float nv[NT], ng[NT], nb[NT];
        const int tn = (t + NT < ntok) ? t + NT : t;
        GDN_LOAD(nk0, nk1, nq0, nq1, nv, ng, nb, tn);
#pragma unroll
        for (int i = 0; i < NT; ++i) {
            const float kk[8] = {ck0[i].x, ck0[i].y, ck0[i].z, ck0[i].w, ck1[i].x, ck1[i].y, ck1[i].z, ck1[i].w}, qq[8] = {cq0[i].x, cq0[i].y, cq0[i].z, cq0[i].w, cq1[i].x, cq1[i].y, cq1[i].z, cq1[i].w};
            const float eg = __expf(cg[i]);
            float kv = 0.f;
#pragma unroll
            for (int j = 0; j < 8; ++j) kv += S[j] * kk[j];
            kv += __shfl_xor(kv, 1); kv += __shfl_xor(kv, 2); kv += __shfl_xor(kv, 4); kv += __shfl_xor(kv, 8);
            const float u = cb[i] * (cv[i] - eg * kv);
            float o = 0.f;
#pragma unroll
            for (int j = 0; j < 8; ++j) { S[j] = eg * S[j] + kk[j] * u; o += S[j] * qq[j]; }
            o += __shfl_xor(o, 1); o += __shfl_xor(o, 2); o += __shfl_xor(o, 4); o += __shfl_xor(o, 8);
            if ((lane & 15) == 0) GO[(row0 + t + i) * ld + h * HD + e] = o;
        }
#pragma unroll
        for (int i = 0; i < NT; ++i) { ck0[i] = nk0[i]; ck1[i] = nk1[i]; cq0[i] = nq0[i]; cq1[i] = nq1[i]; cv[i] = nv[i]; cg[i] = ng[i]; cb[i] = nb[i]; }
    }
#undef GDN_LOAD
#pragma unroll
    for (int i = 0; i < 8; ++i) Sout[(size_t)(d0 + i) * HD + e] = S[i];
}

__device__ __forceinline__ void sb_query_simple(Frame& F, int b, int h, int t, LAS float* qs) {
    const bf16* Qb = WSP(bf16, WS_Q); const bf16* Kb = WSP(bf16, WS_K); const bf16* Vb = WSP(bf16, WS_V); bf16* MIX = WSP(bf16, WS_MIX);
    const size_t row = (size_t)b * T + t; const int lane = F.lane;
    { const unsigned w = *(const unsigned*)(Qb + row * SBW + h * HD + 2 * lane); qs[2 * lane] = bf_lo(w); qs[2 * lane + 1] = bf_hi(w); }
    LDS_WAIT(); asm volatile("" ::: "memory");
    const float ch = F.in[12][h];
    float o0 = 0.f, o1 = 0.f, R = 0.f;
    const int nblk = (t + 63) >> 6;
    for (int blk = nblk - 1; blk >= 0; --blk) {
        const int k0 = blk * 64, key = k0 + lane; const bool valid = key < t;
        const v4u* kr = (const v4u*)(Kb + ((size_t)b * T + key) * SBW + h * HD);
        float dot = 0.f;
#pragma unroll
        for (int c = 0; c < 16; ++c) { const v4u w = kr[c]; const f32x4 qa = *(const LAS f32x4*)(qs + 8 * c), qb = *(const LAS f32x4*)(qs + 8 * c + 4);
            dot += bf_lo(w.x) * qa.x + bf_hi(w.x) * qa.y + bf_lo(w.y) * qa.z + bf_hi(w.y) * qa.w + bf_lo(w.z) * qb.x + bf_hi(w.z) * qb.y + bf_lo(w.w) * qb.z + bf_hi(w.w) * qb.w; }
        const float z = dot * SB_SCALE + ch;
        const float sp = softplus_f(z);
        const float L = valid ? -sp : 0.f, lb = z - sp;
        float s = L;
#pragma unroll
        for (int o = 1; o < 64; o <<= 1) { const float tmp = __shfl_down(s, o); if (lane + o < 64) s += tmp; }
        const float tot = __shfl(s, 0);
        const float a = valid ? __expf(lb + (s - L) + R) : 0.f;
        R += tot;
        const bf16* vr = Vb + ((size_t)b * T + k0) * SBW + h * HD + 2 * lane;
#pragma unroll 8
        for (int j = 0; j < 64; ++j) { const float aj = __shfl(a, j); const unsigned w = *(const unsigned*)(vr + (size_t)j * SBW); o0 += aj * bf_lo(w); o1 += aj * bf_hi(w); }
    }
    const float ss = wave_sum(o0 * o0 + o1 * o1); const float rs = rsqrtf(ss * (1.f / HD) + EPS);
    const float* nw = F.in[13];
    *(unsigned*)(MIX + row * D + h * HD + 2 * lane) = pk2(o0 * rs * nw[2 * lane], o1 * rs * nw[2 * lane + 1]);
}

__device__ __forceinline__ void sb_decode_segment(Frame& F, int b, int h, int seg) {
    const float* q = SSP(S_PROJ) + (size_t)b * IN_COLS + h * HD;
    const float* CK = F.in[2]; const float* CV = F.in[3]; const int* PT = (const int*)F.in[4];
    const int lane = F.lane, half = lane >> 5, l32 = lane & 31;
    const f32x4 q4 = *(const f32x4*)(q + 4 * l32);
    const float ch = F.in[12][h];
    f32x4 o4 = {0.f, 0.f, 0.f, 0.f}; float R = 0.f;
    for (int blk = 7; blk >= 0; --blk) {
        const int p0 = seg * 512 + blk * 64;
        const int page = PT[b * NPAGES + (p0 >> 7)];
        const size_t base = (((size_t)page * PAGE + (p0 & 127)) * NH + h) * HD;
        float z = 0.f;
#pragma unroll 16
        for (int i = 0; i < 32; ++i) {
            const f32x4 k4 = *(const f32x4*)(CK + base + (size_t)(2 * i + half) * (NH * HD) + 4 * l32);
            float p = (k4.x * q4.x + k4.y * q4.y) + (k4.z * q4.z + k4.w * q4.w);
            p += __shfl_xor(p, 1); p += __shfl_xor(p, 2); p += __shfl_xor(p, 4); p += __shfl_xor(p, 8); p += __shfl_xor(p, 16);
            const float pe = __shfl(p, 0), po = __shfl(p, 32);
            if (lane == 2 * i) z = pe; if (lane == 2 * i + 1) z = po;
        }
        z = z * SB_SCALE + ch;
        const float sp = softplus_f(z);
        const float L = -sp, lb = z - sp;
        float s = L;
#pragma unroll
        for (int o = 1; o < 64; o <<= 1) { const float tmp = __shfl_down(s, o); if (lane + o < 64) s += tmp; }
        const float tot = __shfl(s, 0);
        const float a = __expf(lb + (s - L) + R);
        R += tot;
#pragma unroll 16
        for (int i = 0; i < 32; ++i) { const float aj = __shfl(a, 2 * i + half); const f32x4 v = *(const f32x4*)(CV + base + (size_t)(2 * i + half) * (NH * HD) + 4 * l32); o4 += aj * v; }
    }
    o4.x += __shfl_xor(o4.x, 32); o4.y += __shfl_xor(o4.y, 32); o4.z += __shfl_xor(o4.z, 32); o4.w += __shfl_xor(o4.w, 32);
    float* P = SSP(S_PART) + ((size_t)(b * NH + h) * DSEG + seg) * DPART;
    if (half == 0) *(f32x4*)(P + 4 * l32) = o4; if (lane == 0) P[128] = R;
}

__device__ __forceinline__ unsigned offb(unsigned row, unsigned ch) { return 256u * row + 16u * (ch ^ (((row & 3u) << 2) | ((row >> 2) & 3u))); }
constexpr float LOG2E = 1.4426950408889634f;

__device__ __forceinline__ void sb_attn_unit(Frame& F, int b, int h, int qb) {
    const bf16* Qb = WSP(bf16, WS_Q); const bf16* Kb = WSP(bf16, WS_K); const bf16* Vb = WSP(bf16, WS_V); bf16* MIX = WSP(bf16, WS_MIX);
    const int lane = F.lane, r32 = lane & 31, hh = lane >> 5;
    const int q0w = 256 * qb + 32 * F.wave;
    LAS unsigned char* KB0 = F.lds + RING_OFF; LAS unsigned char* VB0 = F.lds + RING_OFF + 32768;
    bf16x8 qf[8];
    { const bf16* qp = Qb + ((size_t)b * T + q0w + r32) * SBW + h * HD + 8 * hh;
#pragma unroll
      for (int s = 0; s < 8; ++s) qf[s] = *(const bf16x8*)(qp + 16 * s); }
    const float k1 = SB_SCALE * LOG2E, k2 = F.in[12][h] * LOG2E;
    f32x16 oacc[4];
#pragma unroll
    for (int d = 0; d < 4; ++d)
#pragma unroll
        for (int i = 0; i < 16; ++i) oacc[d][i] = 0.f;
    float R = 1.f;
    const int nt = 4 * qb + 4;
    const int srow = F.tid >> 4, sch = F.tid & 15;
    const size_t gbase = ((size_t)b * T) * SBW + h * HD + sch * 8;
    v4u rk[2], rv[2];
#define SB_LOAD(k0_) do { _Pragma("unroll") for (int i_ = 0; i_ < 2; ++i_) { const size_t o_ = gbase + (size_t)((k0_) + srow + 32 * i_) * SBW; rk[i_] = *(const v4u*)(Kb + o_); rv[i_] = *(const v4u*)(Vb + o_); } } while (0)
    const unsigned kwo = (unsigned)((sch >> 1) * 1024 + srow * 32 + (((sch & 1) ^ ((srow >> 3) & 1)) * 16));
    const unsigned vwo = (unsigned)((((srow >> 3) * 4 + (sch >> 2)) * 512) + (srow & 7) * 64 + (sch & 3) * 16);
#define SB_WRITE(buf_) do { _Pragma("unroll") for (int i_ = 0; i_ < 2; ++i_) { *(LAS v4u*)(KB0 + (buf_) * 16384 + kwo + i_ * 8192) = rk[i_]; *(LAS v4u*)(VB0 + (buf_) * 16384 + vwo + i_ * 8192) = rv[i_]; } } while (0)
    SB_LOAD(64 * (nt - 1)); SB_WRITE(0);
    __syncthreads();
    const int tq = (lane & 15) >> 2, tp = lane & 3, tblk = (lane >> 4) & 1;
    const unsigned kro = (unsigned)(r32 * 32 + ((hh ^ ((r32 >> 3) & 1)) * 16));
    const unsigned vro = (unsigned)((4 * hh + tq) * 64 + tblk * 32 + tp * 8);
    for (int it = 0; it < nt; ++it) {
        const int kt = nt - 1 - it, buf = it & 1, k0 = 64 * kt;
        if (it + 1 < nt) SB_LOAD(64 * (kt - 1));
        if (k0 < q0w + 31) {
            const bool diag = (k0 + 63 >= q0w);
            LAS unsigned char* Kt = KB0 + buf * 16384; LAS unsigned char* Vt = VB0 + buf * 16384;
            f32x16 sacc[2];
#pragma unroll
            for (int kb = 0; kb < 2; ++kb) {
#pragma unroll
                for (int i = 0; i < 16; ++i) sacc[kb][i] = 0.f;
#pragma unroll
                for (int s = 0; s < 8; ++s) { const bf16x8 kf = *(const LAS bf16x8*)(Kt + kro + (kb * 8 + s) * 1024); sacc[kb] = __builtin_amdgcn_mfma_f32_32x32x16_bf16(kf, qf[s], sacc[kb], 0, 0, 0); }
            }
            float after = R;
            unsigned pp[2][8];
            const int qabs = q0w + r32;
#define SB_TILE(DIAG_) do { _Pragma("unroll") for (int kb = 1; kb >= 0; --kb) _Pragma("unroll") for (int g = 3; g >= 0; --g) { \
                    float be[4], m[4]; \
                    _Pragma("unroll") for (int j = 0; j < 4; ++j) { \
                        const float e = __builtin_amdgcn_exp2f(-(sacc[kb][4 * g + j] * k1 + k2)); \
                        be[j] = __builtin_amdgcn_rcpf(1.0f + e); m[j] = 1.0f - be[j]; \
                        if (DIAG_) { const bool vd = (k0 + 32 * kb + 8 * g + 4 * hh + j) < qabs; be[j] = vd ? be[j] : 0.f; m[j] = vd ? m[j] : 1.f; } } \
                    const float s3 = m[3], s2 = m[2] * s3, s1 = m[1] * s2, s0 = m[0] * s1; \
                    const float p4 = __shfl_xor(s0, 32); \
                    const float base = after * (hh == 0 ? p4 : 1.0f); \
                    const float a0 = be[0] * s1 * base, a1 = be[1] * s2 * base, a2 = be[2] * s3 * base, a3 = be[3] * base; \
                    after *= s0 * p4; \
                    pp[kb][2 * g] = cvt2bf(a0, a1); pp[kb][2 * g + 1] = cvt2bf(a2, a3); } } while (0)
            if (diag) SB_TILE(true); else SB_TILE(false);
#undef SB_TILE
            R = after;
#pragma unroll
            for (int kb = 0; kb < 2; ++kb)
#pragma unroll
                for (int sp = 0; sp < 2; ++sp) {
                    const v4u pw = {pp[kb][4 * sp], pp[kb][4 * sp + 1], pp[kb][4 * sp + 2], pp[kb][4 * sp + 3]};
                    const bf16x8 pf = __builtin_bit_cast(bf16x8, pw);
                    const int keybase = 32 * kb + 16 * sp;
#pragma unroll
                    for (int db = 0; db < 4; ++db) {
                        const s16x4 lo = __builtin_amdgcn_ds_read_tr16_b64_v4i16((LAS s16x4*)(Vt + vro + ((keybase >> 3) * 4 + db) * 512));
                        const s16x4 hi = __builtin_amdgcn_ds_read_tr16_b64_v4i16((LAS s16x4*)(Vt + vro + (((keybase >> 3) + 1) * 4 + db) * 512));
                        const bf16x8 vf = __builtin_shufflevector(lo, hi, 0, 1, 2, 3, 4, 5, 6, 7);
                        oacc[db] = __builtin_amdgcn_mfma_f32_32x32x16_bf16(vf, pf, oacc[db], 0, 0, 0);
                    }
                }
        }
        if (it + 1 < nt) SB_WRITE(buf ^ 1);
        __syncthreads();
    }
#undef SB_LOAD
#undef SB_WRITE
    float ss = 0.f;
#pragma unroll
    for (int d = 0; d < 4; ++d)
#pragma unroll
        for (int i = 0; i < 16; ++i) ss += oacc[d][i] * oacc[d][i];
    ss += __shfl_xor(ss, 32);
    const float rs = rsqrtf(ss * (1.f / HD) + EPS);
    const float* nw = F.in[13];
    bf16* op = MIX + ((size_t)b * T + q0w + r32) * D + h * HD + 4 * hh;
#pragma unroll
    for (int d = 0; d < 4; ++d)
#pragma unroll
        for (int g = 0; g < 4; ++g) { const int dd = 32 * d + 8 * g + 4 * hh; const f32x4 w4 = *(const f32x4*)(nw + dd);
            v2u w; w.x = cvt2bf(oacc[d][4 * g] * rs * w4.x, oacc[d][4 * g + 1] * rs * w4.y); w.y = cvt2bf(oacc[d][4 * g + 2] * rs * w4.z, oacc[d][4 * g + 3] * rs * w4.w);
            *(v2u*)(op + 32 * d + 8 * g) = w; }
}

constexpr int GREC_A = 57344;
constexpr int GREC_WF = 0, GREC_QF = 16384, GREC_QKF = 32768, GREC_KTF = 40960, GREC_UF = GREC_A, GREC_BYTES = GREC_A + 16384;
constexpr int NCHUNK = T / 64;
constexpr int PL_TK = 0, PL_TQ = 16384, PL_TKBG = 32768, PL_TKT = 49152, PL_TVB = 65536, PL_LOW = 81920  , PL_TT = 98304  , PL_GC = 107520  , PL_BETA = 107776, PL_CW = 108032  ;
__device__ __forceinline__ unsigned rowimg(unsigned row, unsigned c16) { return ((row >> 5) * 8 + (c16 >> 1)) * 1024 + (row & 31) * 32 + (((c16 & 1) ^ ((row >> 3) & 1)) * 16); }
__device__ __forceinline__ unsigned trimg(unsigned row, unsigned c16) { return ((row >> 3) * 4 + (c16 >> 2)) * 512 + (row & 7) * 64 + (c16 & 3) * 16; }

__device__ __forceinline__ void gdn_prep_unit(Frame& F, int chain, int ci, unsigned char* rec, float* EGp) {
    int lane = F.lane, tid = F.tid; asm volatile("" : "+v"(lane), "+v"(tid));
    const int b = chain >> 3, h = chain & 7, r32 = lane & 31, hh = lane >> 5;
    const size_t R0 = (size_t)b * T + 64 * ci;
    unsigned lb0 = 0; asm volatile("" : "+v"(lb0));
    LAS unsigned char* L = F.lds + lb0;
    LAS float* GC = (LAS float*)(L + PL_GC); LAS float* BE = (LAS float*)(L + PL_BETA); LAS float* LOW = (LAS float*)(L + PL_LOW);
    const bf16* CIN = WSP(bf16, WS_CIN); const float* cw = F.in[14];
    for (int i = tid - 64; i >= 0 && i < 4 * 3 * 128; i += 448) { const int j = i / 384, seg = (i / 128) % 3, c = i & 127; ((LAS float*)(L + PL_CW))[i] = cw[j * CONVCH + seg * GW + h * HD + c]; }
    if (F.wave == 0) { float g = WSP(float, WS_G)[(R0 + lane) * NH + h];
#pragma unroll
        for (int o = 1; o < 64; o <<= 1) { const float t = __shfl_up(g, o); if (lane >= o) g += t; }
        GC[lane] = g; BE[lane] = WSP(float, WS_BETA)[(R0 + lane) * NH + h]; }
    __syncthreads();
    {
        const int t = tid >> 3, sub = tid & 7; const int tseq = 64 * ci + t;
        const float gc = GC[t], gl = GC[63], be = BE[t];
        const float egc = __expf(gc), egl = __expf(gl - gc);
        float val[3][16];
#pragma unroll
        for (int seg = 0; seg < 3; ++seg) {
            const int ch = seg * GW + h * HD + 16 * sub;
            float a[16];
#pragma unroll
            for (int e = 0; e < 16; ++e) a[e] = 0.f;
#pragma unroll
            for (int j = 0; j < 4; ++j) if (tseq - 3 + j >= 0) {
                const v4u w0 = *(const v4u*)(CIN + (R0 + t - 3 + j) * CONVCH + ch), w1 = *(const v4u*)(CIN + (R0 + t - 3 + j) * CONVCH + ch + 8);
                const unsigned ww[8] = {w0.x, w0.y, w0.z, w0.w, w1.x, w1.y, w1.z, w1.w};
                const LAS f32x4* wl = (const LAS f32x4*)(L + PL_CW + ((j * 3 + seg) * 128 + 16 * sub) * 4);
                const f32x4 c0 = wl[0], c1 = wl[1], c2 = wl[2], c3 = wl[3];
                const float cwv[16] = {c0.x, c0.y, c0.z, c0.w, c1.x, c1.y, c1.z, c1.w, c2.x, c2.y, c2.z, c2.w, c3.x, c3.y, c3.z, c3.w};
#pragma unroll
                for (int e = 0; e < 8; ++e) { a[2 * e] += bf_lo(ww[e]) * cwv[2 * e]; a[2 * e + 1] += bf_hi(ww[e]) * cwv[2 * e + 1]; }
            }
            float ss = 0.f;
#pragma unroll
            for (int e = 0; e < 16; ++e) { a[e] = silu_f(a[e]); ss += a[e] * a[e]; }
            if (seg < 2) { ss += __shfl_xor(ss, 1); ss += __shfl_xor(ss, 2); ss += __shfl_xor(ss, 4); float sc = rsqrtf(ss + 1e-6f); if (seg == 0) sc *= SB_SCALE;
#pragma unroll
                for (int e = 0; e < 16; ++e) a[e] *= sc; }
#pragma unroll
            for (int e = 0; e < 16; ++e) val[seg][e] = a[e];
        }
#define PK8(dst, src, mul, o) do { dst.x = cvt2bf(src[o] * (mul), src[o + 1] * (mul)); dst.y = cvt2bf(src[o + 2] * (mul), src[o + 3] * (mul)); dst.z = cvt2bf(src[o + 4] * (mul), src[o + 5] * (mul)); dst.w = cvt2bf(src[o + 6] * (mul), src[o + 7] * (mul)); } while (0)
        v4u p0, p1;
        PK8(p0, val[1], 1.0f, 0); PK8(p1, val[1], 1.0f, 8); *(LAS v4u*)(L + PL_TK + rowimg(t, 2 * sub)) = p0; *(LAS v4u*)(L + PL_TK + rowimg(t, 2 * sub + 1)) = p1;
        PK8(p0, val[1], be * egc, 0); PK8(p1, val[1], be * egc, 8); *(LAS v4u*)(L + PL_TKBG + trimg(t, 2 * sub)) = p0; *(LAS v4u*)(L + PL_TKBG + trimg(t, 2 * sub + 1)) = p1;
        PK8(p0, val[1], egl, 0); PK8(p1, val[1], egl, 8); *(LAS v4u*)(L + PL_TKT + trimg(t, 2 * sub)) = p0; *(LAS v4u*)(L + PL_TKT + trimg(t, 2 * sub + 1)) = p1;
        PK8(p0, val[0], 1.0f, 0); PK8(p1, val[0], 1.0f, 8); *(LAS v4u*)(L + PL_TQ + rowimg(t, 2 * sub)) = p0; *(LAS v4u*)(L + PL_TQ + rowimg(t, 2 * sub + 1)) = p1;
        PK8(p0, val[2], be, 0); PK8(p1, val[2], be, 8); *(LAS v4u*)(L + PL_TVB + trimg(t, 2 * sub)) = p0; *(LAS v4u*)(L + PL_TVB + trimg(t, 2 * sub + 1)) = p1;
        { float qg[16];
#pragma unroll
          for (int e = 0; e < 16; ++e) qg[e] = val[0][e] * egc;
          unsigned char* qf = rec + GREC_QF + ((t >> 5) * 8 + sub) * 1024 + (t & 31) * 16;
          v4u f0, f1; f0.x = cvt2bf(qg[0], qg[1]); f0.y = cvt2bf(qg[2], qg[3]); f0.z = cvt2bf(qg[8], qg[9]); f0.w = cvt2bf(qg[10], qg[11]);
          f1.x = cvt2bf(qg[4], qg[5]); f1.y = cvt2bf(qg[6], qg[7]); f1.z = cvt2bf(qg[12], qg[13]); f1.w = cvt2bf(qg[14], qg[15]);
          *(v4u*)qf = f0; *(v4u*)(qf + 512) = f1; }
#undef PK8
        if (tid == 0) *EGp = __expf(gl);
    }
    __syncthreads();
    {
        const int which = F.wave >> 2, ta = (F.wave >> 1) & 1, tb = F.wave & 1;
        const unsigned aro = r32 * 32 + ((hh ^ ((r32 >> 3) & 1)) * 16);
        f32x16 acc;
#pragma unroll
        for (int i = 0; i < 16; ++i) acc[i] = 0.f;
        const bool zero_tile = (which == 0) ? (ta < tb) : (ta > tb);
        if (!zero_tile) {
#pragma unroll
            for (int ks = 0; ks < 8; ++ks) {
                const bf16x8 af = *(const LAS bf16x8*)(L + PL_TK + aro + (ta * 8 + ks) * 1024);
                const bf16x8 bfr = *(const LAS bf16x8*)(L + (which == 0 ? PL_TK : PL_TQ) + aro + (tb * 8 + ks) * 1024);
                acc = __builtin_amdgcn_mfma_f32_32x32x16_bf16(af, bfr, acc, 0, 0, 0);
            }
        }
        if (which == 0) {
            const int s = 32 * tb + r32; const float gs = GC[s];
#pragma unroll
            for (int g = 0; g < 4; ++g) { const int c0 = 32 * ta + 8 * g + 4 * hh; const f32x4 gc4 = *(const LAS f32x4*)(GC + c0), be4 = *(const LAS f32x4*)(BE + c0);
#pragma unroll
                for (int j = 0; j < 4; ++j) { const float e = __expf(fminf(gc4[j] - gs, 0.f)); const float v = be4[j] * acc[4 * g + j] * e; LOW[(c0 + j) * 64 + s] = (c0 + j > s) ? v : 0.f; } }
        } else {
            const int c = 32 * tb + r32; const float gcc = GC[c]; float v[16];
#pragma unroll
            for (int g = 0; g < 4; ++g) { const int s0 = 32 * ta + 8 * g + 4 * hh; const f32x4 gc4 = *(const LAS f32x4*)(GC + s0);
#pragma unroll
                for (int j = 0; j < 4; ++j) { const float e = __expf(fminf(gcc - gc4[j], 0.f)); const float x = acc[4 * g + j] * e; v[4 * g + j] = (c >= s0 + j) ? x : 0.f; } }
#pragma unroll
            for (int s = 0; s < 2; ++s) { v4u f; f.x = cvt2bf(v[8 * s], v[8 * s + 1]); f.y = cvt2bf(v[8 * s + 2], v[8 * s + 3]); f.z = cvt2bf(v[8 * s + 4], v[8 * s + 5]); f.w = cvt2bf(v[8 * s + 6], v[8 * s + 7]);
                *(v4u*)(rec + GREC_QKF + (tb * 4 + 2 * ta + s) * 1024 + lane * 16) = f; }
        }
    }
    __syncthreads();
    if (F.wave == 0) {
        float Tc[64];
#pragma unroll
        for (int c = 0; c < 64; ++c) {
            float a0 = 0.f, a1 = 0.f, a2 = 0.f, a3 = 0.f;
#pragma unroll
            for (int s4 = 0; s4 < (c + 3) / 4; ++s4) { const f32x4 l4 = *(const LAS f32x4*)(LOW + c * 64 + 4 * s4);
                a0 += l4.x * Tc[4 * s4]; if (4 * s4 + 1 < c) a1 += l4.y * Tc[4 * s4 + 1]; if (4 * s4 + 2 < c) a2 += l4.z * Tc[4 * s4 + 2]; if (4 * s4 + 3 < c) a3 += l4.w * Tc[4 * s4 + 3]; }
            Tc[c] = ((c == lane) ? 1.f : 0.f) - ((a0 + a1) + (a2 + a3));
        }
#pragma unroll
        for (int c = 0; c < 64; ++c) *(LAS bf16*)(L + PL_TT + c * 144 + lane * 2) = (bf16)f2bf(Tc[c]);
    }
    __syncthreads();
    {
        const int tq = (lane & 15) >> 2, tp = lane & 3, tblk = (lane >> 4) & 1;
        const unsigned trn = hh * 2048 + tq * 64 + tblk * 32 + tp * 8;
        const unsigned trm = (4 * hh + tq) * 64 + tblk * 32 + tp * 8;
        const unsigned tro = r32 * 144 + hh * 16;
        {
            const int ct = F.wave >> 2, et = F.wave & 3; f32x16 acc;
#pragma unroll
            for (int i = 0; i < 16; ++i) acc[i] = 0.f;
#pragma unroll
            for (int ks = 0; ks < 4; ++ks) {
                const bf16x8 af = *(const LAS bf16x8*)(L + PL_TT + tro + ct * 32 * 144 + ks * 32);
                const s16x4 lo = __builtin_amdgcn_ds_read_tr16_b64_v4i16((LAS s16x4*)(L + PL_TVB + trn + ks * 4096 + et * 512));
                const s16x4 hi = __builtin_amdgcn_ds_read_tr16_b64_v4i16((LAS s16x4*)(L + PL_TVB + trn + ks * 4096 + et * 512 + 256));
                acc = __builtin_amdgcn_mfma_f32_32x32x16_bf16(af, __builtin_shufflevector(lo, hi, 0, 1, 2, 3, 4, 5, 6, 7), acc, 0, 0, 0);
            }
            v4u f0, f1; f0.x = cvt2bf(acc[0], acc[1]); f0.y = cvt2bf(acc[2], acc[3]); f0.z = cvt2bf(acc[4], acc[5]); f0.w = cvt2bf(acc[6], acc[7]);
            f1.x = cvt2bf(acc[8], acc[9]); f1.y = cvt2bf(acc[10], acc[11]); f1.z = cvt2bf(acc[12], acc[13]); f1.w = cvt2bf(acc[14], acc[15]);
            unsigned char* up = rec + GREC_UF + (et * 2 + ct) * 2048 + lane * 32; *(v4u*)up = f0; *(v4u*)(up + 16) = f1;
        }
        {
            const int dt = F.wave >> 1, ct = F.wave & 1; f32x16 acc;
#pragma unroll
            for (int i = 0; i < 16; ++i) acc[i] = 0.f;
#pragma unroll
            for (int ks = 0; ks < 4; ++ks) {
                const s16x4 lo = __builtin_amdgcn_ds_read_tr16_b64_v4i16((LAS s16x4*)(L + PL_TKBG + trn + ks * 4096 + dt * 512));
                const s16x4 hi = __builtin_amdgcn_ds_read_tr16_b64_v4i16((LAS s16x4*)(L + PL_TKBG + trn + ks * 4096 + dt * 512 + 256));
                const bf16x8 bfr = *(const LAS bf16x8*)(L + PL_TT + tro + ct * 32 * 144 + ks * 32);
                acc = __builtin_amdgcn_mfma_f32_32x32x16_bf16(__builtin_shufflevector(lo, hi, 0, 1, 2, 3, 4, 5, 6, 7), bfr, acc, 0, 0, 0);
            }
#pragma unroll
            for (int s = 0; s < 2; ++s) { v4u f; f.x = cvt2bf(-acc[8 * s], -acc[8 * s + 1]); f.y = cvt2bf(-acc[8 * s + 2], -acc[8 * s + 3]); f.z = cvt2bf(-acc[8 * s + 4], -acc[8 * s + 5]); f.w = cvt2bf(-acc[8 * s + 6], -acc[8 * s + 7]);
                *(v4u*)(rec + GREC_WF + (ct * 8 + 2 * dt + s) * 1024 + lane * 16) = f; }
        }
        {
#pragma unroll
            for (int q = 0; q < 2; ++q) { const int f = 2 * F.wave + q, dt = f >> 2, ksp = f & 3;
                const s16x4 lo = __builtin_amdgcn_ds_read_tr16_b64_v4i16((LAS s16x4*)(L + PL_TKT + trm + (2 * ksp) * 2048 + dt * 512));
                const s16x4 hi = __builtin_amdgcn_ds_read_tr16_b64_v4i16((LAS s16x4*)(L + PL_TKT + trm + (2 * ksp + 1) * 2048 + dt * 512));
                const bf16x8 kf = __builtin_shufflevector(lo, hi, 0, 1, 2, 3, 4, 5, 6, 7);
                *(bf16x8*)(rec + GREC_KTF + (dt * 4 + ksp) * 1024 + lane * 16) = kf; }
        }
    }
    __syncthreads();
}

__device__ __forceinline__ void gdn_scan_chain(Frame& F, int chain) {
    const int b = chain >> 3, h = chain & 7, lane = F.lane, r32 = lane & 31, hh = lane >> 5, et = F.wave;
    const unsigned char* recs = F.ws + WS_GREC + (size_t)chain * NCHUNK * GREC_BYTES;
    const float* EG = WSP(float, WS_GEG) + chain * NCHUNK;
    float* GO = WSP(float, WS_GO);
    LAS unsigned char* L = F.lds;
    f32x16 S[4];
#pragma unroll
    for (int d = 0; d < 4; ++d)
#pragma unroll
        for (int i = 0; i < 16; ++i) S[d][i] = 0.f;
#define GS_DMA(ci_, slot_) do { const unsigned char* g_ = recs + (size_t)(ci_) * GREC_BYTES + lane * 16; \
        _Pragma("unroll") for (int p_ = 0; p_ < 7; ++p_) __builtin_amdgcn_global_load_lds((const unsigned*)(g_ + (F.wave + 8 * p_) * 1024), (LAS unsigned*)(L + (slot_) * GREC_A + (F.wave + 8 * p_) * 1024), 16, 0, 0); } while (0)
    v4u un[2][2];
#define GS_ULOAD(ci_) do { if (F.wave < 4) { const unsigned char* u_ = recs + (size_t)(ci_) * GREC_BYTES + GREC_UF + (et * 2) * 2048 + lane * 32; \
        un[0][0] = *(const v4u*)u_; un[0][1] = *(const v4u*)(u_ + 16); un[1][0] = *(const v4u*)(u_ + 2048); un[1][1] = *(const v4u*)(u_ + 2048 + 16); } } while (0)
    GS_DMA(0, 0); GS_ULOAD(0);
    __syncthreads();
    for (int ci = 0; ci < NCHUNK; ++ci) {
        const int slot = ci & 1;
        v4u uc[2][2];
#pragma unroll
        for (int a = 0; a < 2; ++a) { uc[a][0] = un[a][0]; uc[a][1] = un[a][1]; }
        if (ci + 1 < NCHUNK) { GS_DMA(ci + 1, slot ^ 1); GS_ULOAD(ci + 1); }
        if (F.wave < 4) {
            const LAS unsigned char* A = L + slot * GREC_A + lane * 16;
            const float eg = EG[ci];
            bf16x8 sf[8];
#pragma unroll
            for (int ks = 0; ks < 8; ++ks) { const int d = ks >> 1, s = ks & 1; v4u w; w.x = cvt2bf(S[d][8 * s], S[d][8 * s + 1]); w.y = cvt2bf(S[d][8 * s + 2], S[d][8 * s + 3]); w.z = cvt2bf(S[d][8 * s + 4], S[d][8 * s + 5]); w.w = cvt2bf(S[d][8 * s + 6], S[d][8 * s + 7]); sf[ks] = __builtin_bit_cast(bf16x8, w); }
            f32x16 vn[2];
#pragma unroll
            for (int ct = 0; ct < 2; ++ct) {
                const unsigned uw[8] = {uc[ct][0].x, uc[ct][0].y, uc[ct][0].z, uc[ct][0].w, uc[ct][1].x, uc[ct][1].y, uc[ct][1].z, uc[ct][1].w};
#pragma unroll
                for (int i = 0; i < 8; ++i) { vn[ct][2 * i] = bf_lo(uw[i]); vn[ct][2 * i + 1] = bf_hi(uw[i]); }
#pragma unroll
                for (int ks = 0; ks < 8; ++ks) vn[ct] = __builtin_amdgcn_mfma_f32_32x32x16_bf16(*(const LAS bf16x8*)(A + GREC_WF + (ct * 8 + ks) * 1024), sf[ks], vn[ct], 0, 0, 0);
            }
            bf16x8 vf[4];
#pragma unroll
            for (int ks = 0; ks < 4; ++ks) { const int ct = ks >> 1, s = ks & 1; v4u w; w.x = cvt2bf(vn[ct][8 * s], vn[ct][8 * s + 1]); w.y = cvt2bf(vn[ct][8 * s + 2], vn[ct][8 * s + 3]); w.z = cvt2bf(vn[ct][8 * s + 4], vn[ct][8 * s + 5]); w.w = cvt2bf(vn[ct][8 * s + 6], vn[ct][8 * s + 7]); vf[ks] = __builtin_bit_cast(bf16x8, w); }
            float* gop = GO + ((size_t)b * T + 64 * ci + 4 * hh) * GW + h * HD + 32 * et + r32;
#pragma unroll
            for (int ct = 0; ct < 2; ++ct) {
                f32x16 o;
#pragma unroll
                for (int i = 0; i < 16; ++i) o[i] = 0.f;
#pragma unroll
                for (int ks = 0; ks < 8; ++ks) o = __builtin_amdgcn_mfma_f32_32x32x16_bf16(*(const LAS bf16x8*)(A + GREC_QF + (ct * 8 + ks) * 1024), sf[ks], o, 0, 0, 0);
#pragma unroll
                for (int ks = 0; ks < 4; ++ks) o = __builtin_amdgcn_mfma_f32_32x32x16_bf16(*(const LAS bf16x8*)(A + GREC_QKF + (ct * 4 + ks) * 1024), vf[ks], o, 0, 0, 0);
#pragma unroll
                for (int g = 0; g < 4; ++g) { float* gp = gop + (size_t)(32 * ct + 8 * g) * GW; asm volatile("" : "+v"(gp));
                    gp[0] = o[4 * g]; gp[GW] = o[4 * g + 1]; gp[2 * GW] = o[4 * g + 2]; gp[3 * GW] = o[4 * g + 3]; }
            }
#pragma unroll
            for (int d = 0; d < 4; ++d) {
#pragma unroll
                for (int i = 0; i < 16; ++i) S[d][i] *= eg;
#pragma unroll
                for (int ks = 0; ks < 4; ++ks) S[d] = __builtin_amdgcn_mfma_f32_32x32x16_bf16(*(const LAS bf16x8*)(A + GREC_KTF + (d * 4 + ks) * 1024), vf[ks], S[d], 0, 0, 0);
            }
        }
        __syncthreads();
    }
#undef GS_DMA
#undef GS_ULOAD
    if (F.wave < 4) { float* so = F.out + OUT_GREC + (size_t)chain * HD * HD + 32 * et + r32;
#pragma unroll
        for (int d = 0; d < 4; ++d)
#pragma unroll
            for (int i = 0; i < 16; ++i) so[(size_t)(32 * d + (i & 3) + 8 * (i >> 2) + 4 * hh) * HD] = S[d][i]; }
}

#ifndef REP_PHASE
#define REP_PHASE -1
#endif
#ifndef REP_N
#define REP_N 0
#endif
#ifndef REP_SCAN
#define REP_SCAN 0
#endif
#ifndef REP_ATTN
#define REP_ATTN 0
#endif

__device__ __forceinline__ void p2_mixers(Frame& F, unsigned* qctr) {
    _Pragma("unroll") for (int rs_ = 0; rs_ < 1 + REP_SCAN; ++rs_) if (F.bid < NB * NH) gdn_scan_chain(F, F.bid);
    __syncthreads();
    _Pragma("unroll") for (int ra_ = 0; ra_ < 1 + REP_ATTN; ++ra_)
    for (int u = F.bid; u < NB * NH * 16; u += F.G) { const int bh = u & 15, qb = u >> 4; sb_attn_unit(F, bh >> 3, bh & 7, qb); }
    const int gw = F.bid * NWAVES + F.wave, NGW = F.G * NWAVES;
    for (int it = gw; it < MS * NH * 32; it += NGW) {
        const int chain = it >> 5, slice = it & 31, b = chain >> 3, h = chain & 7;
        gdn_recur_wave<false>(SSP(S_GQ), SSP(S_GK), SSP(S_GV), SSP(S_G), SSP(S_BETA), GW, NH, (size_t)b, 1, h, slice,
                              F.in[6] + (size_t)chain * HD * HD, F.out + OUT_GRECS + (size_t)chain * HD * HD, SSP(S_GO), F.lane);
    }
    for (;;) {
        const unsigned v = __hip_atomic_fetch_add(qctr, 1u, __ATOMIC_RELAXED, __HIP_MEMORY_SCOPE_AGENT);
        const int it = (int)(__builtin_amdgcn_readfirstlane(v) >> 6);
        if (it >= MS * NH * DSEG) break;
        const int bh = it / DSEG, seg = it % DSEG; sb_decode_segment(F, bh >> 3, bh & 7, seg);
    }
}

__device__ __forceinline__ void p2_finish(Frame& F) {
    const int gw = F.bid * NWAVES + F.wave, NGW = F.G * NWAVES;
    const float* GO = WSP(float, WS_GO); const bf16* Zb = WSP(bf16, WS_Z); bf16* MIX = WSP(bf16, WS_MIX); const float* gnw = F.in[17];
    for (int it = gw; it < M * NH; it += NGW) {
        const int row = it >> 3, h = it & 7;
        const f32x2 o = *(const f32x2*)(GO + (size_t)row * GW + h * HD + 2 * F.lane);
        const float rs = rsqrtf(wave_sum(o.x * o.x + o.y * o.y) * (1.f / HD) + EPS);
        const unsigned zw = *(const unsigned*)(Zb + (size_t)row * GW + h * HD + 2 * F.lane);
        *(unsigned*)(MIX + (size_t)row * D + SBW + h * HD + 2 * F.lane) = pk2(o.x * rs * gnw[2 * F.lane] * silu_f(bf_lo(zw)), o.y * rs * gnw[2 * F.lane + 1] * silu_f(bf_hi(zw)));
    }
    if (F.bid == F.G - 1) {
        for (int bh = F.wave; bh < MS * NH; bh += NWAVES) {
            const int b = bh >> 3, h = bh & 7;
            { const f32x2 o = *(const f32x2*)(SSP(S_GO) + (size_t)b * GW + h * HD + 2 * F.lane);
              const float rs = rsqrtf(wave_sum(o.x * o.x + o.y * o.y) * (1.f / HD) + EPS);
              const float* z = SSP(S_PROJ) + (size_t)b * IN_COLS + O_GZ + h * HD + 2 * F.lane;
              float* mo = SSP(S_MIX) + (size_t)b * D + SBW + h * HD + 2 * F.lane;
              mo[0] = o.x * rs * gnw[2 * F.lane] * silu_f(z[0]); mo[1] = o.y * rs * gnw[2 * F.lane + 1] * silu_f(z[1]); }
            { float o0 = 0.f, o1 = 0.f, R = 0.f;
              for (int seg = DSEG - 1; seg >= 0; --seg) { const float* P = SSP(S_PART) + ((size_t)bh * DSEG + seg) * DPART; const float e = __expf(R); o0 += e * P[2 * F.lane]; o1 += e * P[2 * F.lane + 1]; R += P[128]; }
              const float rs = rsqrtf(wave_sum(o0 * o0 + o1 * o1) * (1.f / HD) + EPS); const float* nw = F.in[13];
              float* mo = SSP(S_MIX) + (size_t)b * D + h * HD + 2 * F.lane; mo[0] = o0 * rs * nw[2 * F.lane]; mo[1] = o1 * rs * nw[2 * F.lane + 1]; }
        }
    }
}

__device__ __forceinline__ void p4b_fixup(Frame& F) {
    const float* TAIL = WSP(float, WS_TAIL); const float* FIXG = WSP(float, WS_FIXG); const float* FIXU = WSP(float, WS_FIXU); bf16* ACT = WSP(bf16, WS_ACT); const float* cw = F.in[22];
    const int total = 32 * 2 * DFF;
    for (int i = F.bid * 512 + F.tid; i < total; i += F.G * 512) {
        const int pm = i / (2 * DFF), rr = (i / DFF) & 1, c = i % DFF;
        if ((pm & 15) == 0) continue;
        const float t0 = TAIL[((size_t)(pm - 1) * 2 + 0) * DFF + c], t1 = TAIL[((size_t)(pm - 1) * 2 + 1) * DFF + c];
        float g = FIXG[((size_t)pm * 2 + rr) * DFF + c];
        g += (rr == 0) ? (cw[c] * t0 + cw[DFF + c] * t1) : (cw[c] * t1);
        ACT[(size_t)(pm * 256 + rr) * DFF + c] = (bf16)f2bf(silu_f(g) * FIXU[((size_t)pm * 2 + rr) * DFF + c]);
    }
    const float* st = F.in[7]; const float* GP = SSP(S_GP); const float* UP = SSP(S_UP); float* SACT = SSP(S_ACT);
    for (int i = F.bid * 512 + F.tid; i < MS * DFF; i += F.G * 512) {
        const int b = i / DFF, c = i % DFF;
        const float s0 = st[((size_t)b * 2 + 0) * DFF + c], s1 = st[((size_t)b * 2 + 1) * DFF + c], gp = GP[i];
        const float g = cw[c] * s0 + cw[DFF + c] * s1 + cw[2 * DFF + c] * gp;
        SACT[i] = silu_f(g) * UP[i];
        F.out[OUT_FCONVS + ((size_t)b * 2 + 0) * DFF + c] = s1; F.out[OUT_FCONVS + ((size_t)b * 2 + 1) * DFF + c] = gp;
    }
}

__device__ __forceinline__ void p7_final(Frame& F) {
    const int gw = F.bid * NWAVES + F.wave, NGW = F.G * NWAVES;
    const float* fw = F.in[27]; const float* ss3 = (const float*)(F.ctl + CW_SUMSQ3);
    for (int m = gw; m < M; m += NGW) {
        const float rs = rsqrtf(ss3[m] * (1.f / D) + EPS);
        f32x4* y = (f32x4*)(F.out + OUT_Y + (size_t)m * D) + F.lane; const f32x4* w = (const f32x4*)fw + F.lane;
#pragma unroll
        for (int j = 0; j < 8; ++j) y[64 * j] = y[64 * j] * rs * w[64 * j];
    }
    if (F.bid == 0) {
        const int b = F.wave; float v[32]; float s = 0.f;
#pragma unroll
        for (int j = 0; j < 32; ++j) { const int c = F.lane + 64 * j; const float h = SSP(S_H2)[(size_t)b * D + c] + SSP(S_PP)[(size_t)b * D + c] * sigmoid_f(SSP(S_PG)[(size_t)b * D + c]); v[j] = h; s += h * h; }
        const float rs = rsqrtf(wave_sum(s) * (1.f / D) + EPS);
#pragma unroll
        for (int j = 0; j < 32; ++j) { const int c = F.lane + 64 * j; F.out[OUT_YS + (size_t)b * D + c] = v[j] * rs * fw[c]; }
    }
}

constexpr int NPHASES = 12;

constexpr int WS_DUMMY_WORDS = 3 * M;
constexpr int N_LAUNCHES = MK_N_LAUNCHES;
struct Args { const float* in[28]; float* out; unsigned char* ws; int ph_lo, ph_hi; };
__global__ void __launch_bounds__(NWAVES * 64, 2) hymba_fwd(Args args) {
    extern __shared__ __attribute__((aligned(16))) unsigned char lds[];
    Frame F;
    F.lds = (LAS unsigned char*)lds;
    F.MISC = (volatile LAS unsigned*)(F.lds + MISC_OFF);
    F.tid = threadIdx.x; F.lane = F.tid & 63; F.wave = __builtin_amdgcn_readfirstlane(F.tid >> 6);
    F.G = gridDim.x; F.bid = blockIdx.x;
    F.ws = args.ws; F.ctl = (unsigned*)(args.ws + WS_CTL); F.out = args.out;
#pragma unroll
    for (int i = 0; i < 28; ++i) F.in[i] = args.in[i];
    for (int u = F.tid; u < (LDS_BYTES - LDSCTL_OFF) / 4; u += NWAVES * 64) ((LAS unsigned*)(F.lds + LDSCTL_OFF))[u] = 0u;
    __syncthreads();
    XcdBarrier bar; bar.bar = F.ctl + CW_BAR; bar.x = 0; bar.st = nullptr;
    if (N_LAUNCHES == 1) bar = xcd_barrier_post(F.ctl + CW_BAR, F.MISC + 8);
#define GRID_BAR() do { if (N_LAUNCHES == 1) xcd_barrier(bar); } while (0)
    const int lo = args.ph_lo, hi = args.ph_hi;
#define IN(k) (lo <= (k) && (k) < hi)
#define NREP(k) ((k) == REP_PHASE ? 1 + REP_N : 1)
    float* ss1 = (float*)(F.ctl + CW_SUMSQ1); float* ss2 = (float*)(F.ctl + CW_SUMSQ2); float* ss3 = (float*)(F.ctl + CW_SUMSQ3); float* dummy = WSP(float, WS_DUMMY);

    if (IN(0)) { _Pragma("unroll") for (int rep = 0; rep < NREP(0); ++rep) p0_prologue(F); GRID_BAR(); }
    if (IN(1)) { _Pragma("unroll") for (int rep = 0; rep < NREP(1); ++rep) {
        { pg8::Gemm g{WSP(bf16, WS_XN), WSP(bf16, WS_WIN), M, NPROJ_PAD, D}; pg8::StaticOrder S; S.init(M, NPROJ_PAD, F.G, F.bid);
          pg8::EpiProj E{WSP(bf16, WS_Q), WSP(bf16, WS_K), WSP(bf16, WS_V), WSP(bf16, WS_CIN), WSP(bf16, WS_Z), F.out + OUT_K, F.out + OUT_V, F.out + OUT_GCONV, WSP(float, WS_G), WSP(float, WS_BETA), F.in[15], F.in[16]};
          pg8::gemm_phase<pg8::EpiProj, pg8::StaticOrder, true, true>(F.lds + RING_OFF, g, S, E); }
        { pg8::Gemm g{WSP(bf16, WS_PB), WSP(bf16, WS_WPP), M, D, PLE}; pg8::StaticOrder S; S.init(M, D, F.G, F.bid);
          pg8::EpiF32 E{WSP(float, WS_PP), D};
          pg8::gemm_phase<pg8::EpiF32, pg8::StaticOrder, true, true>(F.lds + RING_OFF, g, S, E); }
        { SEpiStore E{SSP(S_PROJ), IN_COLS, IN_COLS}; sample_gemm(F, SSP(S_A), D, false, WSP(bf16, WS_WIN), 225, E); }
        }
        GRID_BAR();
    }
    if (IN(2)) { _Pragma("unroll") for (int rep = 0; rep < NREP(2); ++rep) {
        for (int u = F.bid; u < NB * NH * NCHUNK; u += F.G) { const int chain = u & 15, ci = u >> 4;
            gdn_prep_unit(F, chain, ci, F.ws + WS_GREC + ((size_t)chain * NCHUNK + ci) * GREC_BYTES, WSP(float, WS_GEG) + chain * NCHUNK + ci); }
        gdn_prep_sample(F); }
        GRID_BAR(); }
    if (IN(3)) { _Pragma("unroll") for (int rep = 0; rep < NREP(3); ++rep) p2_mixers(F, F.ctl + CW_QUEUE + 64 * rep); GRID_BAR(); }
    if (IN(4)) { _Pragma("unroll") for (int rep = 0; rep < NREP(4); ++rep) p2_finish(F); GRID_BAR(); }
    if (IN(5)) { _Pragma("unroll") for (int rep = 0; rep < NREP(5); ++rep) {
        { pg8::Gemm g{WSP(bf16, WS_MIX), WSP(bf16, WS_WOUT), M, D, D}; pg8::StaticOrder S; S.init(M, D, F.G, F.bid);
          pg8::EpiResid E{F.in[0], WSP(float, WS_H1), WSP(bf16, WS_H1B), rep == 0 ? ss1 : dummy, D};
          pg8::gemm_phase<pg8::EpiResid, pg8::StaticOrder, true, true>(F.lds + RING_OFF, g, S, E); }
        { SEpiAdd E{F.in[1], SSP(S_H1), D}; sample_gemm(F, SSP(S_MIX), D, false, WSP(bf16, WS_WOUT), D / 32, E); }
        }
        GRID_BAR();
    }
    if (IN(6)) { _Pragma("unroll") for (int rep = 0; rep < NREP(6); ++rep) {
        { pg8::Gemm g{WSP(bf16, WS_H1B), WSP(bf16, WS_WGU), M, NGU, D}; pg8::StaticOrder S; S.init(M, NGU, F.G, F.bid);
          pg8::EpiGateUp E{ss1, F.in[22], WSP(bf16, WS_ACT), WSP(float, WS_TAIL), WSP(float, WS_FIXG), WSP(float, WS_FIXU), F.out + OUT_FCONV, (PG8_LAS float*)(F.lds + HALO_OFF)};
          pg8::gemm_phase<pg8::EpiGateUp, pg8::StaticOrder, true, true>(F.lds + RING_OFF, g, S, E); }
        { SEpiGateUp E{SSP(S_GP), SSP(S_UP)}; sample_gemm(F, SSP(S_H1), D, true, WSP(bf16, WS_WGU), NGU / 32, E); }
        }
        GRID_BAR();
    }
    if (IN(7)) { _Pragma("unroll") for (int rep = 0; rep < NREP(7); ++rep) p4b_fixup(F); GRID_BAR(); }
    if (IN(8)) { _Pragma("unroll") for (int rep = 0; rep < NREP(8); ++rep) {
        { pg8::Gemm g{WSP(bf16, WS_ACT), WSP(bf16, WS_WDN), M, D, DFF}; pg8::StaticOrder S; S.init(M, D, F.G, F.bid);
          pg8::EpiResid E{WSP(float, WS_H1), WSP(float, WS_H2), WSP(bf16, WS_H2B), rep == 0 ? ss2 : dummy, D};
          pg8::gemm_phase<pg8::EpiResid, pg8::StaticOrder, true, true>(F.lds + RING_OFF, g, S, E); }
        { SEpiAdd E{SSP(S_H1), SSP(S_H2), D}; sample_gemm(F, SSP(S_ACT), DFF, false, WSP(bf16, WS_WDN), D / 32, E); }
        }
        GRID_BAR();
    }
    if (IN(9)) { _Pragma("unroll") for (int rep = 0; rep < NREP(9); ++rep) {
        { pg8::Gemm g{WSP(bf16, WS_H2B), WSP(bf16, WS_WPG), M, D, D}; pg8::StaticOrder S; S.init(M, D, F.G, F.bid);
          pg8::EpiPle E{WSP(float, WS_H2), WSP(float, WS_PP), ss2, F.out + OUT_Y, rep == 0 ? ss3 : dummy, D};
          pg8::gemm_phase<pg8::EpiPle, pg8::StaticOrder, true, true>(F.lds + RING_OFF, g, S, E); }
        { SEpiStore E{SSP(S_PG), D, D}; sample_gemm(F, SSP(S_H2), D, true, WSP(bf16, WS_WPG), D / 32, E); }
        { SEpiStore E{SSP(S_PP), D, D}; sample_gemm(F, F.in[9], PLE, false, WSP(bf16, WS_WPP), D / 32, E); }
        }
        GRID_BAR();
    }
    if (IN(10)) { p7_final(F); }
#undef IN
#undef GRID_BAR
}

extern "C" void kernel_launch(void* const* d_in, const int* in_sizes, int n_in, void* d_out, int out_size, void* d_ws, size_t ws_size, hipStream_t stream) {
    static int grid = 0;
    if (grid == 0) {
        if (n_in != 28 || (size_t)out_size != OUT_END || ws_size < WS_END) { fprintf(stderr, "kernel_launch: unexpected sizes n_in %d out %d ws %zu (need %zu, %zu)\n", n_in, out_size, ws_size, (size_t)OUT_END, (size_t)WS_END); grid = -1; return; }
        int dev = 0, cus = 0, per_cu = 0;
        if (hipGetDevice(&dev) != hipSuccess || hipDeviceGetAttribute(&cus, hipDeviceAttributeMultiprocessorCount, dev) != hipSuccess) { grid = -1; return; }
        if (hipFuncSetAttribute((const void*)hymba_fwd, hipFuncAttributeMaxDynamicSharedMemorySize, LDS_BYTES) != hipSuccess) { fprintf(stderr, "kernel_launch: hipFuncSetAttribute failed\n"); grid = -1; return; }
        if (hipOccupancyMaxActiveBlocksPerMultiprocessor(&per_cu, (const void*)hymba_fwd, NWAVES * 64, LDS_BYTES) != hipSuccess || per_cu < 1) { fprintf(stderr, "kernel_launch: occupancy query says %d\n", per_cu); }
        (void)hipGetLastError();
        grid = cus;
    }
    if (grid < 0) return;
    (void)hipMemsetAsync((char*)d_ws + WS_CTL, 0, CTL_ZERO_BYTES, stream);
    Args a{};
    for (int i = 0; i < 28; ++i) a.in[i] = (const float*)d_in[i];
    a.out = (float*)d_out; a.ws = (unsigned char*)d_ws;
    if (N_LAUNCHES == 1) { a.ph_lo = 0; a.ph_hi = NPHASES; hipLaunchKernelGGL(hymba_fwd, dim3(grid), dim3(NWAVES * 64), LDS_BYTES, stream, a); }
    else for (int p = 0; p < 11; ++p) { a.ph_lo = p; a.ph_hi = p + 1; hipLaunchKernelGGL(hymba_fwd, dim3(grid), dim3(NWAVES * 64), LDS_BYTES, stream, a); }
}
```

Measured before the change: 1.782 ms.

## Use bf16 residual intermediates, defer weight conversion into idle GEMM phases

Residual and PLE intermediates (H1/H2/PP) are now stored and reloaded only as bf16 with permuted B columns, so each lane writes 8 contiguous values per store and fp32 traffic is cut. Weight transposition for the FFN and PLE matrices moves out of the prologue into leftover workgroups during phases 1 and 6, double-buffering loads. Input pointers are read from the kernarg segment instead of being kept in a 28-entry frame array, and sigmoid/silu use the hardware reciprocal. Register-pinning asm barriers are added in the GEMM. The risks are reduced precision for residuals and an LDS size increase.

Result: faster. 1.594 ms (-10.5%).

```diff
diff --git a/kernel.hip b/kernel.hip
--- a/kernel.hip
+++ b/kernel.hip
@@ -37,8 +37,10 @@
 __device__ __forceinline__ unsigned cvt_pk_bf16(float lo, float hi) { unsigned r; asm volatile("v_cvt_pk_bf16_f32 %0, %1, %2" : "=v"(r) : "v"(lo), "v"(hi)); return r; }
 template <class Epi, class Sched, bool ALIGN_EPI = false, bool SP2 = false>
 __device__ __forceinline__ void gemm_phase(PG8_LAS unsigned char* lds, const Gemm g, const Sched& S, const Epi& E) {
-    const int tid = threadIdx.x, wid = __builtin_amdgcn_readfirstlane(tid >> 6), lane = tid & 63, wr = wid >> 2, wc = wid & 3, fr = lane & 15, fq = lane >> 4;
-    const int K = g.K, nt = K / BK;
+    int tid = threadIdx.x; asm volatile("" : "+v"(tid));
+    const int wid = __builtin_amdgcn_readfirstlane(tid >> 6), lane = tid & 63, wr = wid >> 2, wc = wid & 3, fr = lane & 15, fq = lane >> 4;
+    int K = g.K; asm volatile("" : "+s"(K));
+    const int nt = K / BK;
     unsigned voffA[2], voffB[2];
 #pragma unroll
     for (int i = 0; i < 2; ++i) { int R, C; stage_rc(tid * 16 + i * 8192, R, C); const int Rb = Epi::PERM ? ((R & ~31) + perm32(R & 31)) : R;
@@ -125,7 +127,8 @@
             }
         }
         if constexpr (ALIGN_EPI) { if (wr == 0) PG8_BAR; }
-        if constexpr (!Epi::AFTER_DRAIN) { E(acc, cur, wr, wc, fr, fq); S.done(cur); }
+        if constexpr (!Epi::AFTER_DRAIN) { int fr_e = fr, fq_e = fq; asm volatile("" : "+v"(fr_e), "+v"(fq_e));
+            E(acc, cur, wr, wc, fr_e, fq_e); S.done(cur); }
         if (!has_next) break;
 #pragma unroll
         for (int a = 0; a < 2; ++a)
@@ -182,8 +185,8 @@
 constexpr size_t OUT_END = OUT_FCONVS + (size_t)MS * 2 * DFF;
 
 namespace pg8 {
-__device__ __forceinline__ float silu_f(float x) { return x / (1.0f + __expf(-x)); }
-__device__ __forceinline__ float sigmoid_f(float x) { return 1.0f / (1.0f + __expf(-x)); }
+__device__ __forceinline__ float silu_f(float x) { return x * __builtin_amdgcn_rcpf(1.0f + __expf(-x)); }
+__device__ __forceinline__ float sigmoid_f(float x) { return __builtin_amdgcn_rcpf(1.0f + __expf(-x)); }
 __device__ __forceinline__ float softplus_f(float x) { return fmaxf(x, 0.f) + log1pf(__expf(-fabsf(x))); }
 typedef unsigned u32x2 __attribute__((ext_vector_type(2)));
 
@@ -219,37 +222,43 @@
     }
 };
 
-struct EpiF32 {
-    static constexpr bool PERM = false, AFTER_DRAIN = false;
-    float* C; int ldc;
+struct EpiBf16 {
+    static constexpr bool PERM = true, AFTER_DRAIN = false;
+    bf16_t* O; int ldc;
     __device__ __forceinline__ void operator()(const f32x4 (&acc)[2][2][4][2], const Unit& u, int wr, int wc, int fr, int fq) const {
-        const int row0 = u.pm * BM + wr * 64 + fr, col0 = u.pn * BM + wc * 32 + 4 * fq;
 #pragma unroll
         for (int ai = 0; ai < 2; ++ai)
 #pragma unroll
-            for (int m = 0; m < 4; ++m) { float* rowp = C + (size_t)(row0 + ai * HALF + m * 16) * ldc + col0;
-#pragma unroll
-                for (int bj = 0; bj < 2; ++bj)
-#pragma unroll
-                    for (int n = 0; n < 2; ++n) *(f32x4*)(rowp + bj * HALF + n * 16) = acc[ai][bj][m][n]; }
+            for (int m = 0; m < 4; ++m) { const int r = u.pm * BM + ai * HALF + wr * 64 + m * 16 + fr;
+#pragma unroll
+                for (int bj = 0; bj < 2; ++bj) { const int c8 = u.pn * BM + bj * HALF + wc * 32 + 8 * fq; const f32x4 v0 = acc[ai][bj][m][0], v1 = acc[ai][bj][m][1];
+                    u32x4 w; w.x = cvt_pk_bf16(v0[0], v0[1]); w.y = cvt_pk_bf16(v0[2], v0[3]); w.z = cvt_pk_bf16(v1[0], v1[1]); w.w = cvt_pk_bf16(v1[2], v1[3]);
+                    *(u32x4*)(O + (size_t)r * ldc + c8) = w; } }
     }
 };
 
-struct EpiResid {
-    static constexpr bool PERM = false, AFTER_DRAIN = false;
-    const float* base; float* Hf; bf16_t* Hb; float* sumsq; int ldc;
+__device__ __forceinline__ float bflo(unsigned w) { return __builtin_bit_cast(float, w << 16); }
+__device__ __forceinline__ float bfhi(unsigned w) { return __builtin_bit_cast(float, w & 0xffff0000u); }
+template <bool BF> struct EpiResid {
+    static constexpr bool PERM = true, AFTER_DRAIN = false;
+    const void* base; bf16_t* Hb; float* sumsq; int ldc;
     __device__ __forceinline__ void operator()(const f32x4 (&acc)[2][2][4][2], const Unit& u, int wr, int wc, int fr, int fq) const {
-        const int row0 = u.pm * BM + wr * 64 + fr, col0 = u.pn * BM + wc * 32 + 4 * fq;
 #pragma unroll
         for (int ai = 0; ai < 2; ++ai)
 #pragma unroll
-            for (int m = 0; m < 4; ++m) { const int r = row0 + ai * HALF + m * 16; const size_t off = (size_t)r * ldc + col0; float ss = 0.f;
-#pragma unroll
-                for (int bj = 0; bj < 2; ++bj)
-#pragma unroll
-                    for (int n = 0; n < 2; ++n) { const f32x4 b = *(const f32x4*)(base + off + bj * HALF + n * 16); const f32x4 h = b + acc[ai][bj][m][n];
-                        *(f32x4*)(Hf + off + bj * HALF + n * 16) = h; u32x2 w; w.x = cvt_pk_bf16(h[0], h[1]); w.y = cvt_pk_bf16(h[2], h[3]); *(u32x2*)(Hb + off + bj * HALF + n * 16) = w;
-                        ss += (h[0] * h[0] + h[1] * h[1]) + (h[2] * h[2] + h[3] * h[3]); }
+            for (int m = 0; m < 4; ++m) { const int r = u.pm * BM + ai * HALF + wr * 64 + m * 16 + fr; float ss = 0.f;
+#pragma unroll
+                for (int bj = 0; bj < 2; ++bj) { const int c8 = u.pn * BM + bj * HALF + wc * 32 + 8 * fq; const size_t off = (size_t)r * ldc + c8;
+                    float b[8];
+                    if (BF) { const u32x4 w = *(const u32x4*)((const bf16_t*)base + off); b[0] = bflo(w.x); b[1] = bfhi(w.x); b[2] = bflo(w.y); b[3] = bfhi(w.y); b[4] = bflo(w.z); b[5] = bfhi(w.z); b[6] = bflo(w.w); b[7] = bfhi(w.w); }
+                    else { const f32x4 b0 = *(const f32x4*)((const float*)base + off), b1 = *(const f32x4*)((const float*)base + off + 4); b[0] = b0[0]; b[1] = b0[1]; b[2] = b0[2]; b[3] = b0[3]; b[4] = b1[0]; b[5] = b1[1]; b[6] = b1[2]; b[7] = b1[3]; }
+                    float h[8];
+#pragma unroll
+                    for (int j = 0; j < 4; ++j) { h[j] = b[j] + acc[ai][bj][m][0][j]; h[4 + j] = b[4 + j] + acc[ai][bj][m][1][j]; }
+#pragma unroll
+                    for (int j = 0; j < 8; ++j) ss += h[j] * h[j];
+                    u32x4 w; w.x = cvt_pk_bf16(h[0], h[1]); w.y = cvt_pk_bf16(h[2], h[3]); w.z = cvt_pk_bf16(h[4], h[5]); w.w = cvt_pk_bf16(h[6], h[7]);
+                    *(u32x4*)(Hb + off) = w; }
                 ss += __shfl_xor(ss, 16); ss += __shfl_xor(ss, 32);
                 if (fq == 0) unsafeAtomicAdd(sumsq + r, ss); }
     }
@@ -325,22 +334,25 @@
 };
 
 struct EpiPle {
-    static constexpr bool PERM = false, AFTER_DRAIN = false;
-    const float* H2; const float* PP; const float* sumsq2; float* H3; float* sumsq3; int ldc;
+    static constexpr bool PERM = true, AFTER_DRAIN = false;
+    const bf16_t* H2; const bf16_t* PP; const float* sumsq2; float* H3; float* sumsq3; int ldc;
     __device__ __forceinline__ void operator()(const f32x4 (&acc)[2][2][4][2], const Unit& u, int wr, int wc, int fr, int fq) const {
-        const int row0 = u.pm * BM + wr * 64 + fr, col0 = u.pn * BM + wc * 32 + 4 * fq;
 #pragma unroll
         for (int ai = 0; ai < 2; ++ai)
 #pragma unroll
-            for (int m = 0; m < 4; ++m) { const int r = row0 + ai * HALF + m * 16; const size_t off = (size_t)r * ldc + col0; float ss = 0.f;
+            for (int m = 0; m < 4; ++m) { const int r = u.pm * BM + ai * HALF + wr * 64 + m * 16 + fr; float ss = 0.f;
                 const float rs = rsqrtf(sumsq2[r] * (1.0f / D) + EPS);
 #pragma unroll
-                for (int bj = 0; bj < 2; ++bj)
-#pragma unroll
-                    for (int n = 0; n < 2; ++n) { const f32x4 b = *(const f32x4*)(H2 + off + bj * HALF + n * 16), p = *(const f32x4*)(PP + off + bj * HALF + n * 16); const f32x4 a = acc[ai][bj][m][n]; f32x4 h;
-#pragma unroll
-                        for (int j = 0; j < 4; ++j) h[j] = b[j] + p[j] * sigmoid_f(a[j] * rs);
-                        *(f32x4*)(H3 + off + bj * HALF + n * 16) = h; ss += (h[0] * h[0] + h[1] * h[1]) + (h[2] * h[2] + h[3] * h[3]); }
+                for (int bj = 0; bj < 2; ++bj) { const int c8 = u.pn * BM + bj * HALF + wc * 32 + 8 * fq; const size_t off = (size_t)r * ldc + c8;
+                    const u32x4 hw = *(const u32x4*)(H2 + off), pw = *(const u32x4*)(PP + off);
+                    const float hb[8] = {bflo(hw.x), bfhi(hw.x), bflo(hw.y), bfhi(hw.y), bflo(hw.z), bfhi(hw.z), bflo(hw.w), bfhi(hw.w)};
+                    const float pb[8] = {bflo(pw.x), bfhi(pw.x), bflo(pw.y), bfhi(pw.y), bflo(pw.z), bfhi(pw.z), bflo(pw.w), bfhi(pw.w)};
+                    float h[8];
+#pragma unroll
+                    for (int j = 0; j < 4; ++j) { h[j] = hb[j] + pb[j] * sigmoid_f(acc[ai][bj][m][0][j] * rs); h[4 + j] = hb[4 + j] + pb[4 + j] * sigmoid_f(acc[ai][bj][m][1][j] * rs); }
+#pragma unroll
+                    for (int j = 0; j < 8; ++j) ss += h[j] * h[j];
+                    *(f32x4*)(H3 + off) = (f32x4){h[0], h[1], h[2], h[3]}; *(f32x4*)(H3 + off + 4) = (f32x4){h[4], h[5], h[6], h[7]}; }
                 ss += __shfl_xor(ss, 16); ss += __shfl_xor(ss, 32);
                 if (fq == 0) unsafeAtomicAdd(sumsq3 + r, ss); }
     }
@@ -372,6 +384,7 @@
 constexpr size_t WS_GK = WS_GQ + (size_t)M * GW * 4;
 constexpr size_t WS_GV = WS_GK + (size_t)M * GW * 4;
 constexpr size_t WS_GO = WS_GV + (size_t)M * GW * 4;
+constexpr size_t WS_GSF = WS_GO;
 constexpr size_t WS_MIX = WS_GO + (size_t)M * GW * 4;
 constexpr size_t WS_H1 = WS_MIX + (size_t)M * D * 2;
 constexpr size_t WS_H1B = WS_H1 + (size_t)M * D * 4;
@@ -409,8 +422,8 @@
 
 constexpr int RING_OFF = 0, RING_BYTES = 131072;
 constexpr int HALO_OFF = RING_BYTES;
-constexpr int LDSCTL_OFF = RING_BYTES + 8192, MISC_OFF = LDSCTL_OFF + 320;
-constexpr int LDS_BYTES = 147456;
+constexpr int LDSCTL_OFF = 151552, MISC_OFF = LDSCTL_OFF + 320;
+constexpr int LDS_BYTES = 155648;
 constexpr int NWAVES = 8;
 
 #define GAS __attribute__((address_space(1)))
@@ -502,10 +515,14 @@
     volatile LAS unsigned* MISC;
     unsigned* ctl;
     int tid, lane, wave, G, bid;
-    const float* in[28];
     float* out;
     unsigned char* ws;
 };
+__device__ __forceinline__ const float* kin(int i) {
+    const unsigned char __attribute__((address_space(4)))* ka = (const unsigned char __attribute__((address_space(4)))*)__builtin_amdgcn_kernarg_segment_ptr();
+    unsigned off = (unsigned)i * 8u; asm volatile("" : "+s"(off));
+    return *(const float* const __attribute__((address_space(4)))*)(ka + off);
+}
 #define WSP(T_, off) ((T_*)(F.ws + (off)))
 #define SSP(off) ((float*)(F.ws + WS_S) + (off))
 
@@ -515,21 +532,60 @@
     return v;
 }
 
-__device__ __forceinline__ void p0_transpose_item(const float* W, int ldw, int nvalid, int K, bf16* WT, int drow, int k0, int n0, const float* kscale, LAS float* scr, int lane) {
+struct TItem { const float* W; const float* ks; bf16* WT; int ldw, nvalid, K, drow, k0, n0; };
+constexpr int TI_NB_IN = 113;
+constexpr int TI_IN = (D / 64) * TI_NB_IN, TI_OUT = (D / 64) * (D / 64), TI_G = (D / 64) * (DFF / 64), TI_D = (DFF / 64) * (D / 64), TI_PG = TI_OUT, TI_PP = (PLE / 64) * (D / 64);
+__device__ __forceinline__ int ti_count(int set) { return set == 0 ? TI_IN + TI_PP + TI_OUT : set == 1 ? 2 * TI_G : TI_D + TI_PG; }
+__device__ __forceinline__ void ti_decode(Frame& F, int set, int r, TItem& t) {
+    t.ks = nullptr;
+    if (set == 0) {
+        if (r < TI_IN) { const int kb = r / TI_NB_IN, nb = r % TI_NB_IN; t.W = kin(11); t.ldw = IN_COLS; t.nvalid = IN_COLS; t.K = D; t.WT = WSP(bf16, WS_WIN); t.drow = 64 * nb; t.k0 = 64 * kb; t.n0 = 64 * nb; return; } r -= TI_IN;
+        if (r < TI_PP) { const int kb = r / (D / 64), nb = r % (D / 64); t.W = kin(26); t.ldw = D; t.nvalid = D; t.K = PLE; t.WT = WSP(bf16, WS_WPP); t.drow = 64 * nb; t.k0 = 64 * kb; t.n0 = 64 * nb; return; } r -= TI_PP;
+        { const int kb = r / (D / 64), nb = r % (D / 64); t.W = kin(18); t.ldw = D; t.nvalid = D; t.K = D; t.WT = WSP(bf16, WS_WOUT); t.drow = 64 * nb; t.k0 = 64 * kb; t.n0 = 64 * nb; return; }
+    } else if (set == 1) {
+        const int up = r >= TI_G; if (up) r -= TI_G;
+        const int kb = r / (DFF / 64), nb = r % (DFF / 64), n0 = 64 * nb;
+        t.W = up ? kin(21) : kin(20); t.ks = kin(19); t.ldw = DFF; t.nvalid = DFF; t.K = D; t.WT = WSP(bf16, WS_WGU); t.drow = 256 * (n0 >> 7) + 128 * up + (n0 & 127); t.k0 = 64 * kb; t.n0 = n0; return;
+    } else {
+        if (r < TI_D) { const int kb = r / (D / 64), nb = r % (D / 64); t.W = kin(23); t.ldw = D; t.nvalid = D; t.K = DFF; t.WT = WSP(bf16, WS_WDN); t.drow = 64 * nb; t.k0 = 64 * kb; t.n0 = 64 * nb; return; } r -= TI_D;
+        { const int kb = r / (D / 64), nb = r % (D / 64); t.W = kin(25); t.ks = kin(24); t.ldw = D; t.nvalid = D; t.K = D; t.WT = WSP(bf16, WS_WPG); t.drow = 64 * nb; t.k0 = 64 * kb; t.n0 = 64 * nb; return; }
+    }
+}
+__device__ __forceinline__ void ti_load(const TItem& t, f32x4 (&v)[16], float (&sc)[16], int lane) {
+    const int n4 = (lane & 15) * 4, kq = lane >> 4; const bool nv = (t.n0 + n4) < t.nvalid;
+#pragma unroll
+    for (int i = 0; i < 16; ++i) { const int kk = 4 * i + kq;
+        v[i] = nv ? *(const f32x4*)(t.W + (size_t)(t.k0 + kk) * t.ldw + t.n0 + n4) : (f32x4){0.f, 0.f, 0.f, 0.f};
+        sc[i] = t.ks ? t.ks[t.k0 + kk] : 1.f; }
+}
+__device__ __forceinline__ void ti_store(const TItem& t, const f32x4 (&v)[16], const float (&sc)[16], LAS float* scr, int lane) {
     const int n4 = (lane & 15) * 4, kq = lane >> 4;
-    const bool nv = (n0 + n4) < nvalid;
-#pragma unroll 8
-    for (int i = 0; i < 16; ++i) { const int kk = 4 * i + kq;
-        f32x4 v = nv ? *(const f32x4*)(W + (size_t)(k0 + kk) * ldw + n0 + n4) : (f32x4){0.f, 0.f, 0.f, 0.f};
-        if (kscale) v = v * kscale[k0 + kk];
-        LAS float* d = scr + kk * 65 + n4; d[0] = v.x; d[1] = v.y; d[2] = v.z; d[3] = v.w; }
+#pragma unroll
+    for (int i = 0; i < 16; ++i) { const int kk = 4 * i + kq; const f32x4 x = v[i] * sc[i]; LAS float* d = scr + kk * 65 + n4; d[0] = x.x; d[1] = x.y; d[2] = x.z; d[3] = x.w; }
     LDS_WAIT(); asm volatile("" ::: "memory");
     const int c = lane & 7;
 #pragma unroll
     for (int j = 0; j < 8; ++j) { const int n = (lane >> 3) + 8 * j; const LAS float* s = scr + (8 * c) * 65 + n;
         v4u o; o.x = pk2(s[0 * 65], s[1 * 65]); o.y = pk2(s[2 * 65], s[3 * 65]); o.z = pk2(s[4 * 65], s[5 * 65]); o.w = pk2(s[6 * 65], s[7 * 65]);
-        *(v4u*)(WT + (size_t)(drow + n) * K + k0 + 8 * c) = o; }
+        *(v4u*)(t.WT + (size_t)(t.drow + n) * t.K + t.k0 + 8 * c) = o; }
     LDS_WAIT(); asm volatile("" ::: "memory");
+}
+__device__ __forceinline__ void convert_set(Frame& F, int set, int wv, int nw) {
+    if (wv < 0 || wv >= nw) return;
+    LAS float* scr = (LAS float*)(F.lds + RING_OFF + F.wave * 16640);
+    const int n = ti_count(set);
+    int it = wv; if (it >= n) return;
+    TItem cur, nxt; f32x4 vc[16], vn[16]; float sc[16], sn[16];
+    ti_decode(F, set, it, cur); ti_load(cur, vc, sc, F.lane);
+    for (;;) {
+        const int itn = it + nw; const bool hn = itn < n;
+        if (hn) { ti_decode(F, set, itn, nxt); ti_load(nxt, vn, sn, F.lane); }
+        ti_store(cur, vc, sc, scr, F.lane);
+        if (!hn) break;
+        cur = nxt; it = itn;
+#pragma unroll
+        for (int i = 0; i < 16; ++i) { vc[i] = vn[i]; sc[i] = sn[i]; }
+    }
 }
 __device__ __forceinline__ void rms_row(const float* xrow, const float* w, bf16* ob, float* of, int lane) {
     const f32x4* xr = (const f32x4*)xrow + lane; const f32x4* wr_ = (const f32x4*)w + lane;
@@ -544,35 +600,15 @@
 }
 
 __device__ __forceinline__ void p0_prologue(Frame& F) {
-    LAS float* scr = (LAS float*)(F.lds + RING_OFF + F.wave * 16640);
     const int gw = F.bid * NWAVES + F.wave, NGW = F.G * NWAVES;
-    const float* w_in = F.in[11]; const float* w_out = F.in[18]; const float* w_g = F.in[20]; const float* w_u = F.in[21]; const float* w_d = F.in[23]; const float* w_pg = F.in[25]; const float* w_pp = F.in[26];
-    const float* ffn_norm = F.in[19]; const float* ple_norm = F.in[24];
-    bf16* Win = WSP(bf16, WS_WIN); bf16* Wout = WSP(bf16, WS_WOUT); bf16* Wgu = WSP(bf16, WS_WGU); bf16* Wdn = WSP(bf16, WS_WDN); bf16* Wpg = WSP(bf16, WS_WPG); bf16* Wpp = WSP(bf16, WS_WPP);
-    constexpr int NB_IN = 113;
-    constexpr int I_IN = (D / 64) * NB_IN;
-    constexpr int I_OUT = (D / 64) * (D / 64);
-    constexpr int I_G = (D / 64) * (DFF / 64), I_U = I_G;
-    constexpr int I_D = (DFF / 64) * (D / 64);
-    constexpr int I_PG = I_OUT;
-    constexpr int I_PP = (PLE / 64) * (D / 64);
-    constexpr int NITEMS = I_IN + I_OUT + I_G + I_U + I_D + I_PG + I_PP;
-    for (int it = gw; it < NITEMS; it += NGW) {
-        int r = it;
-        if (r < I_IN) { const int kb = r / NB_IN, nb = r % NB_IN; p0_transpose_item(w_in, IN_COLS, IN_COLS, D, Win, 64 * nb, 64 * kb, 64 * nb, nullptr, scr, F.lane); continue; } r -= I_IN;
-        if (r < I_OUT) { const int kb = r / (D / 64), nb = r % (D / 64); p0_transpose_item(w_out, D, D, D, Wout, 64 * nb, 64 * kb, 64 * nb, nullptr, scr, F.lane); continue; } r -= I_OUT;
-        if (r < I_G) { const int kb = r / (DFF / 64), nb = r % (DFF / 64); const int n0 = 64 * nb; p0_transpose_item(w_g, DFF, DFF, D, Wgu, 256 * (n0 >> 7) + (n0 & 127), 64 * kb, n0, ffn_norm, scr, F.lane); continue; } r -= I_G;
-        if (r < I_U) { const int kb = r / (DFF / 64), nb = r % (DFF / 64); const int n0 = 64 * nb; p0_transpose_item(w_u, DFF, DFF, D, Wgu, 256 * (n0 >> 7) + 128 + (n0 & 127), 64 * kb, n0, ffn_norm, scr, F.lane); continue; } r -= I_U;
-        if (r < I_D) { const int kb = r / (D / 64), nb = r % (D / 64); p0_transpose_item(w_d, D, D, DFF, Wdn, 64 * nb, 64 * kb, 64 * nb, nullptr, scr, F.lane); continue; } r -= I_D;
-        if (r < I_PG) { const int kb = r / (D / 64), nb = r % (D / 64); p0_transpose_item(w_pg, D, D, D, Wpg, 64 * nb, 64 * kb, 64 * nb, ple_norm, scr, F.lane); continue; } r -= I_PG;
-        { const int kb = r / (D / 64), nb = r % (D / 64); p0_transpose_item(w_pp, D, D, PLE, Wpp, 64 * nb, 64 * kb, 64 * nb, nullptr, scr, F.lane); }
-    }
+    bf16* Win = WSP(bf16, WS_WIN);
+    convert_set(F, 0, gw, NGW);
     { const size_t z0 = (size_t)7232 * D * 2, z1 = (size_t)NPROJ_PAD * D * 2; v4u* p = (v4u*)((unsigned char*)Win + z0); const size_t n16 = (z1 - z0) / 16;
       for (size_t i = (size_t)F.bid * 512 + F.tid; i < n16; i += (size_t)F.G * 512) p[i] = (v4u){0u, 0u, 0u, 0u}; }
     bf16* XN = WSP(bf16, WS_XN);
-    for (int m = gw; m < M; m += NGW) rms_row(F.in[0] + (size_t)m * D, F.in[10], XN + (size_t)m * D, nullptr, F.lane);
-    if (gw < MS) rms_row(F.in[1] + (size_t)gw * D, F.in[10], nullptr, SSP(S_A) + (size_t)gw * D, F.lane);
-    { const f32x4* p = (const f32x4*)F.in[8]; v2u* o = (v2u*)WSP(bf16, WS_PB); const size_t n4 = (size_t)M * PLE / 4;
+    for (int m = gw; m < M; m += NGW) rms_row(kin(0) + (size_t)m * D, kin(10), XN + (size_t)m * D, nullptr, F.lane);
+    if (gw < MS) rms_row(kin(1) + (size_t)gw * D, kin(10), nullptr, SSP(S_A) + (size_t)gw * D, F.lane);
+    { const f32x4* p = (const f32x4*)kin(8); v2u* o = (v2u*)WSP(bf16, WS_PB); const size_t n4 = (size_t)M * PLE / 4;
       for (size_t i = (size_t)F.bid * 512 + F.tid; i < n4; i += (size_t)F.G * 512) { const f32x4 v = p[i]; o[i] = (v2u){pk2(v.x, v.y), pk2(v.z, v.w)}; } }
 }
 
@@ -621,7 +657,7 @@
 
 __device__ __forceinline__ void gdn_prep_prompt(Frame& F) {
     const int gw = F.bid * NWAVES + F.wave, NGW = F.G * NWAVES;
-    const bf16* CIN = WSP(bf16, WS_CIN); const float* cw = F.in[14];
+    const bf16* CIN = WSP(bf16, WS_CIN); const float* cw = kin(14);
     float* GQ = WSP(float, WS_GQ); float* GK = WSP(float, WS_GK); float* GV = WSP(float, WS_GV);
     for (int it = gw; it < M * NH; it += NGW) {
         const int row = it >> 3, h = it & 7, t = row & (T - 1);
@@ -640,11 +676,11 @@
 }
 __device__ __forceinline__ void gdn_prep_sample(Frame& F) {
     if (F.bid != 0) return;
-    const float* PR = SSP(S_PROJ); const float* hist = F.in[5]; const float* cw = F.in[14];
+    const float* PR = SSP(S_PROJ); const float* hist = kin(5); const float* cw = kin(14);
     for (int i = F.tid; i < MS * SBW; i += 512) { const int b = i >> 10, c = i & 1023; F.out[OUT_KS + i] = PR[(size_t)b * IN_COLS + O_SB_K + c]; F.out[OUT_VS + i] = PR[(size_t)b * IN_COLS + O_SB_V + c]; }
     for (int i = F.tid; i < MS * 3 * CONVCH; i += 512) { const int b = i / (3 * CONVCH), rr = (i / CONVCH) % 3, c = i % CONVCH;
         F.out[OUT_GCONVS + i] = (rr < 2) ? hist[((size_t)b * 3 + rr + 1) * CONVCH + c] : PR[(size_t)b * IN_COLS + O_GQKV + c]; }
-    if (F.tid < 64) { const int b = F.tid >> 3, h = F.tid & 7; SSP(S_G)[F.tid] = -__expf(F.in[15][h]) * softplus_f(PR[(size_t)b * IN_COLS + O_GA + h] + F.in[16][h]); SSP(S_BETA)[F.tid] = sigmoid_f(PR[(size_t)b * IN_COLS + O_GB + h]); }
+    if (F.tid < 64) { const int b = F.tid >> 3, h = F.tid & 7; SSP(S_G)[F.tid] = -__expf(kin(15)[h]) * softplus_f(PR[(size_t)b * IN_COLS + O_GA + h] + kin(16)[h]); SSP(S_BETA)[F.tid] = sigmoid_f(PR[(size_t)b * IN_COLS + O_GB + h]); }
     const int b = F.wave;
     for (int h = 0; h < NH; ++h)
 #pragma unroll
@@ -707,7 +743,7 @@
     const size_t row = (size_t)b * T + t; const int lane = F.lane;
     { const unsigned w = *(const unsigned*)(Qb + row * SBW + h * HD + 2 * lane); qs[2 * lane] = bf_lo(w); qs[2 * lane + 1] = bf_hi(w); }
     LDS_WAIT(); asm volatile("" ::: "memory");
-    const float ch = F.in[12][h];
+    const float ch = kin(12)[h];
     float o0 = 0.f, o1 = 0.f, R = 0.f;
     const int nblk = (t + 63) >> 6;
     for (int blk = nblk - 1; blk >= 0; --blk) {
@@ -731,16 +767,16 @@
         for (int j = 0; j < 64; ++j) { const float aj = __shfl(a, j); const unsigned w = *(const unsigned*)(vr + (size_t)j * SBW); o0 += aj * bf_lo(w); o1 += aj * bf_hi(w); }
     }
     const float ss = wave_sum(o0 * o0 + o1 * o1); const float rs = rsqrtf(ss * (1.f / HD) + EPS);
-    const float* nw = F.in[13];
+    const float* nw = kin(13);
     *(unsigned*)(MIX + row * D + h * HD + 2 * lane) = pk2(o0 * rs * nw[2 * lane], o1 * rs * nw[2 * lane + 1]);
 }
 
 __device__ __forceinline__ void sb_decode_segment(Frame& F, int b, int h, int seg) {
     const float* q = SSP(S_PROJ) + (size_t)b * IN_COLS + h * HD;
-    const float* CK = F.in[2]; const float* CV = F.in[3]; const int* PT = (const int*)F.in[4];
+    const float* CK = kin(2); const float* CV = kin(3); const int* PT = (const int*)kin(4);
     const int lane = F.lane, half = lane >> 5, l32 = lane & 31;
     const f32x4 q4 = *(const f32x4*)(q + 4 * l32);
-    const float ch = F.in[12][h];
+    const float ch = kin(12)[h];
     f32x4 o4 = {0.f, 0.f, 0.f, 0.f}; float R = 0.f;
     for (int blk = 7; blk >= 0; --blk) {
         const int p0 = seg * 512 + blk * 64;
@@ -784,7 +820,7 @@
     { const bf16* qp = Qb + ((size_t)b * T + q0w + r32) * SBW + h * HD + 8 * hh;
 #pragma unroll
       for (int s = 0; s < 8; ++s) qf[s] = *(const bf16x8*)(qp + 16 * s); }
-    const float k1 = SB_SCALE * LOG2E, k2 = F.in[12][h] * LOG2E;
+    const float k1 = SB_SCALE * LOG2E, k2 = kin(12)[h] * LOG2E;
     f32x16 oacc[4];
 #pragma unroll
     for (int d = 0; d < 4; ++d)
@@ -864,7 +900,7 @@
         for (int i = 0; i < 16; ++i) ss += oacc[d][i] * oacc[d][i];
     ss += __shfl_xor(ss, 32);
     const float rs = rsqrtf(ss * (1.f / HD) + EPS);
-    const float* nw = F.in[13];
+    const float* nw = kin(13);
     bf16* op = MIX + ((size_t)b * T + q0w + r32) * D + h * HD + 4 * hh;
 #pragma unroll
     for (int d = 0; d < 4; ++d)
@@ -874,10 +910,9 @@
             *(v2u*)(op + 32 * d + 8 * g) = w; }
 }
 
-constexpr int GREC_A = 57344;
-constexpr int GREC_WF = 0, GREC_QF = 16384, GREC_QKF = 32768, GREC_KTF = 40960, GREC_UF = GREC_A, GREC_BYTES = GREC_A + 16384;
+constexpr int GREC_WF = 0, GREC_KTF = 16384, GREC_UF = 32768, GREC_SCAN = 49152  , GREC_QF = 49152, GREC_QKF = 65536, GREC_BYTES = 73728;
 constexpr int NCHUNK = T / 64;
-constexpr int PL_TK = 0, PL_TQ = 16384, PL_TKBG = 32768, PL_TKT = 49152, PL_TVB = 65536, PL_LOW = 81920  , PL_TT = 98304  , PL_GC = 107520  , PL_BETA = 107776, PL_CW = 108032  ;
+constexpr int PL_LOW = 0  , PL_TK = 16384, PL_TQ = 32768, PL_TKBG = 49152, PL_TKT = 65536, PL_TVB = 81920, PL_TT = 98304  , PL_GC = 107520  , PL_BETA = 107776, PL_CW = 108032  ;
 __device__ __forceinline__ unsigned rowimg(unsigned row, unsigned c16) { return ((row >> 5) * 8 + (c16 >> 1)) * 1024 + (row & 31) * 32 + (((c16 & 1) ^ ((row >> 3) & 1)) * 16); }
 __device__ __forceinline__ unsigned trimg(unsigned row, unsigned c16) { return ((row >> 3) * 4 + (c16 >> 2)) * 512 + (row & 7) * 64 + (c16 & 3) * 16; }
 
@@ -888,7 +923,7 @@
     unsigned lb0 = 0; asm volatile("" : "+v"(lb0));
     LAS unsigned char* L = F.lds + lb0;
     LAS float* GC = (LAS float*)(L + PL_GC); LAS float* BE = (LAS float*)(L + PL_BETA); LAS float* LOW = (LAS float*)(L + PL_LOW);
-    const bf16* CIN = WSP(bf16, WS_CIN); const float* cw = F.in[14];
+    const bf16* CIN = WSP(bf16, WS_CIN); const float* cw = kin(14);
     for (int i = tid - 64; i >= 0 && i < 4 * 3 * 128; i += 448) { const int j = i / 384, seg = (i / 128) % 3, c = i & 127; ((LAS float*)(L + PL_CW))[i] = cw[j * CONVCH + seg * GW + h * HD + c]; }
     if (F.wave == 0) { float g = WSP(float, WS_G)[(R0 + lane) * NH + h];
 #pragma unroll
@@ -900,18 +935,22 @@
         const float gc = GC[t], gl = GC[63], be = BE[t];
         const float egc = __expf(gc), egl = __expf(gl - gc);
         float val[3][16];
+        v4u cin[4][3][2]; float tmask[4];
+#pragma unroll
+        for (int j = 0; j < 4; ++j) { const bool ok = (tseq - 3 + j) >= 0; tmask[j] = ok ? 1.f : 0.f; const size_t rr = ok ? (R0 + t - 3 + j) : R0;
+#pragma unroll
+            for (int seg = 0; seg < 3; ++seg) { const bf16* p = CIN + rr * CONVCH + seg * GW + h * HD + 16 * sub; cin[j][seg][0] = *(const v4u*)p; cin[j][seg][1] = *(const v4u*)(p + 8); } }
 #pragma unroll
         for (int seg = 0; seg < 3; ++seg) {
-            const int ch = seg * GW + h * HD + 16 * sub;
             float a[16];
 #pragma unroll
             for (int e = 0; e < 16; ++e) a[e] = 0.f;
 #pragma unroll
-            for (int j = 0; j < 4; ++j) if (tseq - 3 + j >= 0) {
-                const v4u w0 = *(const v4u*)(CIN + (R0 + t - 3 + j) * CONVCH + ch), w1 = *(const v4u*)(CIN + (R0 + t - 3 + j) * CONVCH + ch + 8);
+            for (int j = 0; j < 4; ++j) {
+                const v4u w0 = cin[j][seg][0], w1 = cin[j][seg][1];
                 const unsigned ww[8] = {w0.x, w0.y, w0.z, w0.w, w1.x, w1.y, w1.z, w1.w};
                 const LAS f32x4* wl = (const LAS f32x4*)(L + PL_CW + ((j * 3 + seg) * 128 + 16 * sub) * 4);
-                const f32x4 c0 = wl[0], c1 = wl[1], c2 = wl[2], c3 = wl[3];
+                const f32x4 c0 = wl[0] * tmask[j], c1 = wl[1] * tmask[j], c2 = wl[2] * tmask[j], c3 = wl[3] * tmask[j];
                 const float cwv[16] = {c0.x, c0.y, c0.z, c0.w, c1.x, c1.y, c1.z, c1.w, c2.x, c2.y, c2.z, c2.w, c3.x, c3.y, c3.z, c3.w};
 #pragma unroll
                 for (int e = 0; e < 8; ++e) { a[2 * e] += bf_lo(ww[e]) * cwv[2 * e]; a[2 * e + 1] += bf_hi(ww[e]) * cwv[2 * e + 1]; }
@@ -1038,10 +1077,10 @@
 }
 
 __device__ __forceinline__ void gdn_scan_chain(Frame& F, int chain) {
-    const int b = chain >> 3, h = chain & 7, lane = F.lane, r32 = lane & 31, hh = lane >> 5, et = F.wave;
+    const int lane = F.lane, r32 = lane & 31, hh = lane >> 5, et = F.wave;
     const unsigned char* recs = F.ws + WS_GREC + (size_t)chain * NCHUNK * GREC_BYTES;
     const float* EG = WSP(float, WS_GEG) + chain * NCHUNK;
-    float* GO = WSP(float, WS_GO);
+    unsigned char* sfr = F.ws + WS_GSF + ((size_t)chain * NCHUNK * 4 + et) * 8192 + lane * 16;
     LAS unsigned char* L = F.lds;
     f32x16 S[4];
 #pragma unroll
@@ -1049,28 +1088,27 @@
 #pragma unroll
         for (int i = 0; i < 16; ++i) S[d][i] = 0.f;
 #define GS_DMA(ci_, slot_) do { const unsigned char* g_ = recs + (size_t)(ci_) * GREC_BYTES + lane * 16; \
-        _Pragma("unroll") for (int p_ = 0; p_ < 7; ++p_) __builtin_amdgcn_global_load_lds((const unsigned*)(g_ + (F.wave + 8 * p_) * 1024), (LAS unsigned*)(L + (slot_) * GREC_A + (F.wave + 8 * p_) * 1024), 16, 0, 0); } while (0)
-    v4u un[2][2];
-#define GS_ULOAD(ci_) do { if (F.wave < 4) { const unsigned char* u_ = recs + (size_t)(ci_) * GREC_BYTES + GREC_UF + (et * 2) * 2048 + lane * 32; \
-        un[0][0] = *(const v4u*)u_; un[0][1] = *(const v4u*)(u_ + 16); un[1][0] = *(const v4u*)(u_ + 2048); un[1][1] = *(const v4u*)(u_ + 2048 + 16); } } while (0)
-    GS_DMA(0, 0); GS_ULOAD(0);
-    __syncthreads();
+        _Pragma("unroll") for (int p_ = 0; p_ < 6; ++p_) __builtin_amdgcn_global_load_lds((const unsigned*)(g_ + (F.wave + 8 * p_) * 1024), (LAS unsigned*)(L + (slot_) * GREC_SCAN + (F.wave + 8 * p_) * 1024), 16, 0, 0); } while (0)
+    const float egv = EG[lane];
+    asm volatile("s_waitcnt vmcnt(0)" ::: "memory");
+    GS_DMA(0, 0); GS_DMA(1, 1);
+    asm volatile("s_waitcnt vmcnt(6)" ::: "memory"); __builtin_amdgcn_s_barrier(); asm volatile("" ::: "memory");
     for (int ci = 0; ci < NCHUNK; ++ci) {
-        const int slot = ci & 1;
-        v4u uc[2][2];
-#pragma unroll
-        for (int a = 0; a < 2; ++a) { uc[a][0] = un[a][0]; uc[a][1] = un[a][1]; }
-        if (ci + 1 < NCHUNK) { GS_DMA(ci + 1, slot ^ 1); GS_ULOAD(ci + 1); }
+        const int slot = ci % 3;
+        { const int cn = (ci + 2 < NCHUNK) ? ci + 2 : ci; GS_DMA(cn, (ci + 2) % 3); }
         if (F.wave < 4) {
-            const LAS unsigned char* A = L + slot * GREC_A + lane * 16;
-            const float eg = EG[ci];
+            const LAS unsigned char* A = L + slot * GREC_SCAN + lane * 16;
+            const float eg = __builtin_bit_cast(float, __builtin_amdgcn_readlane(__builtin_bit_cast(int, egv), ci));
             bf16x8 sf[8];
 #pragma unroll
-            for (int ks = 0; ks < 8; ++ks) { const int d = ks >> 1, s = ks & 1; v4u w; w.x = cvt2bf(S[d][8 * s], S[d][8 * s + 1]); w.y = cvt2bf(S[d][8 * s + 2], S[d][8 * s + 3]); w.z = cvt2bf(S[d][8 * s + 4], S[d][8 * s + 5]); w.w = cvt2bf(S[d][8 * s + 6], S[d][8 * s + 7]); sf[ks] = __builtin_bit_cast(bf16x8, w); }
+            for (int ks = 0; ks < 8; ++ks) { const int d = ks >> 1, s = ks & 1; v4u w; w.x = cvt2bf(S[d][8 * s], S[d][8 * s + 1]); w.y = cvt2bf(S[d][8 * s + 2], S[d][8 * s + 3]); w.z = cvt2bf(S[d][8 * s + 4], S[d][8 * s + 5]); w.w = cvt2bf(S[d][8 * s + 6], S[d][8 * s + 7]); sf[ks] = __builtin_bit_cast(bf16x8, w);
+                *(v4u*)(sfr + (size_t)ci * 32768 + ks * 1024) = w; }
             f32x16 vn[2];
 #pragma unroll
             for (int ct = 0; ct < 2; ++ct) {
-                const unsigned uw[8] = {uc[ct][0].x, uc[ct][0].y, uc[ct][0].z, uc[ct][0].w, uc[ct][1].x, uc[ct][1].y, uc[ct][1].z, uc[ct][1].w};
+                const LAS unsigned char* up = L + slot * GREC_SCAN + GREC_UF + (et * 2 + ct) * 2048 + lane * 32;
+                const v4u u0 = *(const LAS v4u*)up, u1 = *(const LAS v4u*)(up + 16);
+                const unsigned uw[8] = {u0.x, u0.y, u0.z, u0.w, u1.x, u1.y, u1.z, u1.w};
 #pragma unroll
                 for (int i = 0; i < 8; ++i) { vn[ct][2 * i] = bf_lo(uw[i]); vn[ct][2 * i + 1] = bf_hi(uw[i]); }
 #pragma unroll
@@ -1079,20 +1117,6 @@
             bf16x8 vf[4];
 #pragma unroll
             for (int ks = 0; ks < 4; ++ks) { const int ct = ks >> 1, s = ks & 1; v4u w; w.x = cvt2bf(vn[ct][8 * s], vn[ct][8 * s + 1]); w.y = cvt2bf(vn[ct][8 * s + 2], vn[ct][8 * s + 3]); w.z = cvt2bf(vn[ct][8 * s + 4], vn[ct][8 * s + 5]); w.w = cvt2bf(vn[ct][8 * s + 6], vn[ct][8 * s + 7]); vf[ks] = __builtin_bit_cast(bf16x8, w); }
-            float* gop = GO + ((size_t)b * T + 64 * ci + 4 * hh) * GW + h * HD + 32 * et + r32;
-#pragma unroll
-            for (int ct = 0; ct < 2; ++ct) {
-                f32x16 o;
-#pragma unroll
-                for (int i = 0; i < 16; ++i) o[i] = 0.f;
-#pragma unroll
-                for (int ks = 0; ks < 8; ++ks) o = __builtin_amdgcn_mfma_f32_32x32x16_bf16(*(const LAS bf16x8*)(A + GREC_QF + (ct * 8 + ks) * 1024), sf[ks], o, 0, 0, 0);
-#pragma unroll
-                for (int ks = 0; ks < 4; ++ks) o = __builtin_amdgcn_mfma_f32_32x32x16_bf16(*(const LAS bf16x8*)(A + GREC_QKF + (ct * 4 + ks) * 1024), vf[ks], o, 0, 0, 0);
-#pragma unroll
-                for (int g = 0; g < 4; ++g) { float* gp = gop + (size_t)(32 * ct + 8 * g) * GW; asm volatile("" : "+v"(gp));
-                    gp[0] = o[4 * g]; gp[GW] = o[4 * g + 1]; gp[2 * GW] = o[4 * g + 2]; gp[3 * GW] = o[4 * g + 3]; }
-            }
 #pragma unroll
             for (int d = 0; d < 4; ++d) {
 #pragma unroll
@@ -1100,16 +1124,71 @@
 #pragma unroll
                 for (int ks = 0; ks < 4; ++ks) S[d] = __builtin_amdgcn_mfma_f32_32x32x16_bf16(*(const LAS bf16x8*)(A + GREC_KTF + (d * 4 + ks) * 1024), vf[ks], S[d], 0, 0, 0);
             }
-        }
-        __syncthreads();
+            asm volatile("s_waitcnt vmcnt(14) lgkmcnt(0)" ::: "memory");
+        } else {
+            asm volatile("s_waitcnt vmcnt(6)" ::: "memory");
+        }
+        __builtin_amdgcn_s_barrier(); asm volatile("" ::: "memory");
     }
 #undef GS_DMA
-#undef GS_ULOAD
+    asm volatile("s_waitcnt vmcnt(0)" ::: "memory"); __syncthreads();
     if (F.wave < 4) { float* so = F.out + OUT_GREC + (size_t)chain * HD * HD + 32 * et + r32;
 #pragma unroll
         for (int d = 0; d < 4; ++d)
 #pragma unroll
             for (int i = 0; i < 16; ++i) so[(size_t)(32 * d + (i & 3) + 8 * (i >> 2) + 4 * hh) * HD] = S[d][i]; }
+}
+
+__device__ __forceinline__ void gdn_out_unit(Frame& F, int chain, int ci) {
+    int lane = F.lane, tid = F.tid; asm volatile("" : "+v"(lane), "+v"(tid));
+    const int b = chain >> 3, h = chain & 7, r32 = lane & 31, hh = lane >> 5, et = F.wave & 3, ct = F.wave >> 2;
+    const unsigned char* rec = F.ws + WS_GREC + ((size_t)chain * NCHUNK + ci) * GREC_BYTES + lane * 16;
+    const unsigned char* sfp = F.ws + WS_GSF + (((size_t)chain * NCHUNK + ci) * 4 + et) * 8192 + lane * 16;
+    LAS float* OT = (LAS float*)(F.lds);
+    bf16x8 sf[8];
+#pragma unroll
+    for (int ks = 0; ks < 8; ++ks) sf[ks] = *(const bf16x8*)(sfp + ks * 1024);
+    f32x16 vn[2], o;
+#pragma unroll
+    for (int c2 = 0; c2 < 2; ++c2) {
+        const unsigned char* up = F.ws + WS_GREC + ((size_t)chain * NCHUNK + ci) * GREC_BYTES + GREC_UF + (et * 2 + c2) * 2048 + lane * 32;
+        const v4u u0 = *(const v4u*)up, u1 = *(const v4u*)(up + 16);
+        const unsigned uw[8] = {u0.x, u0.y, u0.z, u0.w, u1.x, u1.y, u1.z, u1.w};
+#pragma unroll
+        for (int i = 0; i < 8; ++i) { vn[c2][2 * i] = bf_lo(uw[i]); vn[c2][2 * i + 1] = bf_hi(uw[i]); }
+#pragma unroll
+        for (int ks = 0; ks < 8; ++ks) vn[c2] = __builtin_amdgcn_mfma_f32_32x32x16_bf16(*(const bf16x8*)(rec + GREC_WF + (c2 * 8 + ks) * 1024), sf[ks], vn[c2], 0, 0, 0);
+    }
+#pragma unroll
+    for (int i = 0; i < 16; ++i) o[i] = 0.f;
+#pragma unroll
+    for (int ks = 0; ks < 8; ++ks) o = __builtin_amdgcn_mfma_f32_32x32x16_bf16(*(const bf16x8*)(rec + GREC_QF + (ct * 8 + ks) * 1024), sf[ks], o, 0, 0, 0);
+#pragma unroll
+    for (int ks = 0; ks < 4; ++ks) { const int c2 = ks >> 1, s = ks & 1; v4u w; w.x = cvt2bf(vn[c2][8 * s], vn[c2][8 * s + 1]); w.y = cvt2bf(vn[c2][8 * s + 2], vn[c2][8 * s + 3]); w.z = cvt2bf(vn[c2][8 * s + 4], vn[c2][8 * s + 5]); w.w = cvt2bf(vn[c2][8 * s + 6], vn[c2][8 * s + 7]);
+        o = __builtin_amdgcn_mfma_f32_32x32x16_bf16(*(const bf16x8*)(rec + GREC_QKF + (ct * 4 + ks) * 1024), __builtin_bit_cast(bf16x8, w), o, 0, 0, 0); }
+#pragma unroll
+    for (int i = 0; i < 16; ++i) OT[(32 * ct + (i & 3) + 8 * (i >> 2) + 4 * hh) * 132 + 32 * et + r32] = o[i];
+    __syncthreads();
+    {
+        const int c = tid >> 3, sub = tid & 7; const size_t row = (size_t)b * T + 64 * ci + c;
+        const LAS f32x4* op = (const LAS f32x4*)(OT + c * 132 + 16 * sub);
+        const f32x4 a0 = op[0], a1 = op[1], a2 = op[2], a3 = op[3];
+        float x[16] = {a0.x, a0.y, a0.z, a0.w, a1.x, a1.y, a1.z, a1.w, a2.x, a2.y, a2.z, a2.w, a3.x, a3.y, a3.z, a3.w};
+        float ss = 0.f;
+#pragma unroll
+        for (int e = 0; e < 16; ++e) ss += x[e] * x[e];
+        ss += __shfl_xor(ss, 1); ss += __shfl_xor(ss, 2); ss += __shfl_xor(ss, 4);
+        const float rs = rsqrtf(ss * (1.f / HD) + EPS);
+        const bf16* zp = WSP(bf16, WS_Z) + row * GW + h * HD + 16 * sub; const v4u z0 = *(const v4u*)zp, z1 = *(const v4u*)(zp + 8);
+        const unsigned zw[8] = {z0.x, z0.y, z0.z, z0.w, z1.x, z1.y, z1.z, z1.w};
+        const float* gn = kin(17) + 16 * sub;
+        unsigned ow[8];
+#pragma unroll
+        for (int e = 0; e < 8; ++e) ow[e] = cvt2bf(x[2 * e] * rs * gn[2 * e] * silu_f(bf_lo(zw[e])), x[2 * e + 1] * rs * gn[2 * e + 1] * silu_f(bf_hi(zw[e])));
+        bf16* mp = WSP(bf16, WS_MIX) + row * D + SBW + h * HD + 16 * sub;
+        *(v4u*)mp = (v4u){ow[0], ow[1], ow[2], ow[3]}; *(v4u*)(mp + 8) = (v4u){ow[4], ow[5], ow[6], ow[7]};
+    }
+    __syncthreads();
 }
 
 #ifndef REP_PHASE
@@ -1134,7 +1213,7 @@
     for (int it = gw; it < MS * NH * 32; it += NGW) {
         const int chain = it >> 5, slice = it & 31, b = chain >> 3, h = chain & 7;
         gdn_recur_wave<false>(SSP(S_GQ), SSP(S_GK), SSP(S_GV), SSP(S_G), SSP(S_BETA), GW, NH, (size_t)b, 1, h, slice,
-                              F.in[6] + (size_t)chain * HD * HD, F.out + OUT_GRECS + (size_t)chain * HD * HD, SSP(S_GO), F.lane);
+                              kin(6) + (size_t)chain * HD * HD, F.out + OUT_GRECS + (size_t)chain * HD * HD, SSP(S_GO), F.lane);
     }
     for (;;) {
         const unsigned v = __hip_atomic_fetch_add(qctr, 1u, __ATOMIC_RELAXED, __HIP_MEMORY_SCOPE_AGENT);
@@ -1146,14 +1225,8 @@
 
 __device__ __forceinline__ void p2_finish(Frame& F) {
     const int gw = F.bid * NWAVES + F.wave, NGW = F.G * NWAVES;
-    const float* GO = WSP(float, WS_GO); const bf16* Zb = WSP(bf16, WS_Z); bf16* MIX = WSP(bf16, WS_MIX); const float* gnw = F.in[17];
-    for (int it = gw; it < M * NH; it += NGW) {
-        const int row = it >> 3, h = it & 7;
-        const f32x2 o = *(const f32x2*)(GO + (size_t)row * GW + h * HD + 2 * F.lane);
-        const float rs = rsqrtf(wave_sum(o.x * o.x + o.y * o.y) * (1.f / HD) + EPS);
-        const unsigned zw = *(const unsigned*)(Zb + (size_t)row * GW + h * HD + 2 * F.lane);
-        *(unsigned*)(MIX + (size_t)row * D + SBW + h * HD + 2 * F.lane) = pk2(o.x * rs * gnw[2 * F.lane] * silu_f(bf_lo(zw)), o.y * rs * gnw[2 * F.lane + 1] * silu_f(bf_hi(zw)));
-    }
+    const float* gnw = kin(17);
+    for (int u = F.bid; u < NB * NH * NCHUNK; u += F.G) gdn_out_unit(F, u & 15, u >> 4);
     if (F.bid == F.G - 1) {
         for (int bh = F.wave; bh < MS * NH; bh += NWAVES) {
             const int b = bh >> 3, h = bh & 7;
@@ -1164,14 +1237,14 @@
               mo[0] = o.x * rs * gnw[2 * F.lane] * silu_f(z[0]); mo[1] = o.y * rs * gnw[2 * F.lane + 1] * silu_f(z[1]); }
             { float o0 = 0.f, o1 = 0.f, R = 0.f;
               for (int seg = DSEG - 1; seg >= 0; --seg) { const float* P = SSP(S_PART) + ((size_t)bh * DSEG + seg) * DPART; const float e = __expf(R); o0 += e * P[2 * F.lane]; o1 += e * P[2 * F.lane + 1]; R += P[128]; }
-              const float rs = rsqrtf(wave_sum(o0 * o0 + o1 * o1) * (1.f / HD) + EPS); const float* nw = F.in[13];
+              const float rs = rsqrtf(wave_sum(o0 * o0 + o1 * o1) * (1.f / HD) + EPS); const float* nw = kin(13);
               float* mo = SSP(S_MIX) + (size_t)b * D + h * HD + 2 * F.lane; mo[0] = o0 * rs * nw[2 * F.lane]; mo[1] = o1 * rs * nw[2 * F.lane + 1]; }
         }
     }
 }
 
 __device__ __forceinline__ void p4b_fixup(Frame& F) {
-    const float* TAIL = WSP(float, WS_TAIL); const float* FIXG = WSP(float, WS_FIXG); const float* FIXU = WSP(float, WS_FIXU); bf16* ACT = WSP(bf16, WS_ACT); const float* cw = F.in[22];
+    const float* TAIL = WSP(float, WS_TAIL); const float* FIXG = WSP(float, WS_FIXG); const float* FIXU = WSP(float, WS_FIXU); bf16* ACT = WSP(bf16, WS_ACT); const float* cw = kin(22);
     const int total = 32 * 2 * DFF;
     for (int i = F.bid * 512 + F.tid; i < total; i += F.G * 512) {
         const int pm = i / (2 * DFF), rr = (i / DFF) & 1, c = i % DFF;
@@ -1181,7 +1254,7 @@
         g += (rr == 0) ? (cw[c] * t0 + cw[DFF + c] * t1) : (cw[c] * t1);
         ACT[(size_t)(pm * 256 + rr) * DFF + c] = (bf16)f2bf(silu_f(g) * FIXU[((size_t)pm * 2 + rr) * DFF + c]);
     }
-    const float* st = F.in[7]; const float* GP = SSP(S_GP); const float* UP = SSP(S_UP); float* SACT = SSP(S_ACT);
+    const float* st = kin(7); const float* GP = SSP(S_GP); const float* UP = SSP(S_UP); float* SACT = SSP(S_ACT);
     for (int i = F.bid * 512 + F.tid; i < MS * DFF; i += F.G * 512) {
         const int b = i / DFF, c = i % DFF;
         const float s0 = st[((size_t)b * 2 + 0) * DFF + c], s1 = st[((size_t)b * 2 + 1) * DFF + c], gp = GP[i];
@@ -1193,7 +1266,7 @@
 
 __device__ __forceinline__ void p7_final(Frame& F) {
     const int gw = F.bid * NWAVES + F.wave, NGW = F.G * NWAVES;
-    const float* fw = F.in[27]; const float* ss3 = (const float*)(F.ctl + CW_SUMSQ3);
+    const float* fw = kin(27); const float* ss3 = (const float*)(F.ctl + CW_SUMSQ3);
     for (int m = gw; m < M; m += NGW) {
         const float rs = rsqrtf(ss3[m] * (1.f / D) + EPS);
         f32x4* y = (f32x4*)(F.out + OUT_Y + (size_t)m * D) + F.lane; const f32x4* w = (const f32x4*)fw + F.lane;
@@ -1223,8 +1296,6 @@
     F.tid = threadIdx.x; F.lane = F.tid & 63; F.wave = __builtin_amdgcn_readfirstlane(F.tid >> 6);
     F.G = gridDim.x; F.bid = blockIdx.x;
     F.ws = args.ws; F.ctl = (unsigned*)(args.ws + WS_CTL); F.out = args.out;
-#pragma unroll
-    for (int i = 0; i < 28; ++i) F.in[i] = args.in[i];
     for (int u = F.tid; u < (LDS_BYTES - LDSCTL_OFF) / 4; u += NWAVES * 64) ((LAS unsigned*)(F.lds + LDSCTL_OFF))[u] = 0u;
     __syncthreads();
     XcdBarrier bar; bar.bar = F.ctl + CW_BAR; bar.x = 0; bar.st = nullptr;
@@ -1238,12 +1309,13 @@
     if (IN(0)) { _Pragma("unroll") for (int rep = 0; rep < NREP(0); ++rep) p0_prologue(F); GRID_BAR(); }
     if (IN(1)) { _Pragma("unroll") for (int rep = 0; rep < NREP(1); ++rep) {
         { pg8::Gemm g{WSP(bf16, WS_XN), WSP(bf16, WS_WIN), M, NPROJ_PAD, D}; pg8::StaticOrder S; S.init(M, NPROJ_PAD, F.G, F.bid);
-          pg8::EpiProj E{WSP(bf16, WS_Q), WSP(bf16, WS_K), WSP(bf16, WS_V), WSP(bf16, WS_CIN), WSP(bf16, WS_Z), F.out + OUT_K, F.out + OUT_V, F.out + OUT_GCONV, WSP(float, WS_G), WSP(float, WS_BETA), F.in[15], F.in[16]};
+          pg8::EpiProj E{WSP(bf16, WS_Q), WSP(bf16, WS_K), WSP(bf16, WS_V), WSP(bf16, WS_CIN), WSP(bf16, WS_Z), F.out + OUT_K, F.out + OUT_V, F.out + OUT_GCONV, WSP(float, WS_G), WSP(float, WS_BETA), kin(15), kin(16)};
           pg8::gemm_phase<pg8::EpiProj, pg8::StaticOrder, true, true>(F.lds + RING_OFF, g, S, E); }
         { pg8::Gemm g{WSP(bf16, WS_PB), WSP(bf16, WS_WPP), M, D, PLE}; pg8::StaticOrder S; S.init(M, D, F.G, F.bid);
-          pg8::EpiF32 E{WSP(float, WS_PP), D};
-          pg8::gemm_phase<pg8::EpiF32, pg8::StaticOrder, true, true>(F.lds + RING_OFF, g, S, E); }
+          pg8::EpiBf16 E{WSP(bf16, WS_PP), D};
+          pg8::gemm_phase<pg8::EpiBf16, pg8::StaticOrder, true, true>(F.lds + RING_OFF, g, S, E); }
         { SEpiStore E{SSP(S_PROJ), IN_COLS, IN_COLS}; sample_gemm(F, SSP(S_A), D, false, WSP(bf16, WS_WIN), 225, E); }
+        if (rep == 0) { constexpr int T0 = (29 * 32) % 256; convert_set(F, 1, (F.bid - T0) * NWAVES + F.wave, (F.G - T0) * NWAVES); }
         }
         GRID_BAR();
     }
@@ -1256,35 +1328,36 @@
     if (IN(4)) { _Pragma("unroll") for (int rep = 0; rep < NREP(4); ++rep) p2_finish(F); GRID_BAR(); }
     if (IN(5)) { _Pragma("unroll") for (int rep = 0; rep < NREP(5); ++rep) {
         { pg8::Gemm g{WSP(bf16, WS_MIX), WSP(bf16, WS_WOUT), M, D, D}; pg8::StaticOrder S; S.init(M, D, F.G, F.bid);
-          pg8::EpiResid E{F.in[0], WSP(float, WS_H1), WSP(bf16, WS_H1B), rep == 0 ? ss1 : dummy, D};
-          pg8::gemm_phase<pg8::EpiResid, pg8::StaticOrder, true, true>(F.lds + RING_OFF, g, S, E); }
-        { SEpiAdd E{F.in[1], SSP(S_H1), D}; sample_gemm(F, SSP(S_MIX), D, false, WSP(bf16, WS_WOUT), D / 32, E); }
+          pg8::EpiResid<false> E{kin(0), WSP(bf16, WS_H1B), rep == 0 ? ss1 : dummy, D};
+          pg8::gemm_phase<pg8::EpiResid<false>, pg8::StaticOrder, true, true>(F.lds + RING_OFF, g, S, E); }
+        { SEpiAdd E{kin(1), SSP(S_H1), D}; sample_gemm(F, SSP(S_MIX), D, false, WSP(bf16, WS_WOUT), D / 32, E); }
         }
         GRID_BAR();
     }
     if (IN(6)) { _Pragma("unroll") for (int rep = 0; rep < NREP(6); ++rep) {
         { pg8::Gemm g{WSP(bf16, WS_H1B), WSP(bf16, WS_WGU), M, NGU, D}; pg8::StaticOrder S; S.init(M, NGU, F.G, F.bid);
-          pg8::EpiGateUp E{ss1, F.in[22], WSP(bf16, WS_ACT), WSP(float, WS_TAIL), WSP(float, WS_FIXG), WSP(float, WS_FIXU), F.out + OUT_FCONV, (PG8_LAS float*)(F.lds + HALO_OFF)};
+          pg8::EpiGateUp E{ss1, kin(22), WSP(bf16, WS_ACT), WSP(float, WS_TAIL), WSP(float, WS_FIXG), WSP(float, WS_FIXU), F.out + OUT_FCONV, (PG8_LAS float*)(F.lds + HALO_OFF)};
           pg8::gemm_phase<pg8::EpiGateUp, pg8::StaticOrder, true, true>(F.lds + RING_OFF, g, S, E); }
         { SEpiGateUp E{SSP(S_GP), SSP(S_UP)}; sample_gemm(F, SSP(S_H1), D, true, WSP(bf16, WS_WGU), NGU / 32, E); }
+        if (rep == 0) { constexpr int T1 = (43 * 32) % 256; convert_set(F, 2, (F.bid - T1) * NWAVES + F.wave, (F.G - T1) * NWAVES); }
         }
         GRID_BAR();
     }
     if (IN(7)) { _Pragma("unroll") for (int rep = 0; rep < NREP(7); ++rep) p4b_fixup(F); GRID_BAR(); }
     if (IN(8)) { _Pragma("unroll") for (int rep = 0; rep < NREP(8); ++rep) {
         { pg8::Gemm g{WSP(bf16, WS_ACT), WSP(bf16, WS_WDN), M, D, DFF}; pg8::StaticOrder S; S.init(M, D, F.G, F.bid);
-          pg8::EpiResid E{WSP(float, WS_H1), WSP(float, WS_H2), WSP(bf16, WS_H2B), rep == 0 ? ss2 : dummy, D};
-          pg8::gemm_phase<pg8::EpiResid, pg8::StaticOrder, true, true>(F.lds + RING_OFF, g, S, E); }
+          pg8::EpiResid<true> E{WSP(bf16, WS_H1B), WSP(bf16, WS_H2B), rep == 0 ? ss2 : dummy, D};
+          pg8::gemm_phase<pg8::EpiResid<true>, pg8::StaticOrder, true, true>(F.lds + RING_OFF, g, S, E); }
         { SEpiAdd E{SSP(S_H1), SSP(S_H2), D}; sample_gemm(F, SSP(S_ACT), DFF, false, WSP(bf16, WS_WDN), D / 32, E); }
         }
         GRID_BAR();
     }
     if (IN(9)) { _Pragma("unroll") for (int rep = 0; rep < NREP(9); ++rep) {
         { pg8::Gemm g{WSP(bf16, WS_H2B), WSP(bf16, WS_WPG), M, D, D}; pg8::StaticOrder S; S.init(M, D, F.G, F.bid);
-          pg8::EpiPle E{WSP(float, WS_H2), WSP(float, WS_PP), ss2, F.out + OUT_Y, rep == 0 ? ss3 : dummy, D};
+          pg8::EpiPle E{WSP(bf16, WS_H2B), WSP(bf16, WS_PP), ss2, F.out + OUT_Y, rep == 0 ? ss3 : dummy, D};
           pg8::gemm_phase<pg8::EpiPle, pg8::StaticOrder, true, true>(F.lds + RING_OFF, g, S, E); }
         { SEpiStore E{SSP(S_PG), D, D}; sample_gemm(F, SSP(S_H2), D, true, WSP(bf16, WS_WPG), D / 32, E); }
-        { SEpiStore E{SSP(S_PP), D, D}; sample_gemm(F, F.in[9], PLE, false, WSP(bf16, WS_WPP), D / 32, E); }
+        { SEpiStore E{SSP(S_PP), D, D}; sample_gemm(F, kin(9), PLE, false, WSP(bf16, WS_WPP), D / 32, E); }
         }
         GRID_BAR();
     }
```
